# Kernel tuning notes

Hardware: AMD Instinct MI355X
Metric: run time of the kernel (lower is better)

The kernel has to match this reference:

```python
"""Hybrid diffusion / flow-matching backbone: 4 interleaved layers (mLSTM, GLA, retention, mLSTM).

Each layer is one adaLN-modulated, RMSNorm-pre-normalised, SiLU-gated mixer sub-layer that runs over
the concatenation [context prefix ; latent tokens] with shared weights. Context tokens are modulated by
c_ctx and only read context tokens; latent tokens are modulated by c and read all context and latent tokens.
Every recurrent mixer runs a forward and a backward scan with separate gate/decay parameters and sums them.

Inputs : x (BATCH, SEQ, D_MODEL), c (BATCH, D_MODEL), ctx (BATCH, CTX_LEN, D_MODEL), c_ctx (D_MODEL,),
         plus per-layer weights.
Output : (BATCH, SEQ, D_MODEL) latent stream after the final RMSNorm.
"""
import jax
import jax.numpy as jnp
from jax import lax

D_MODEL = 1024
BATCH = 8
SEQ = 4096
DEPTH = 4

GRID_W = 64
CTX_LEN = 256
N_HEADS = 4
D_INNER = 2 * D_MODEL
HEAD_V = D_INNER // N_HEADS
MLSTM_QK = D_MODEL
MLSTM_HEAD_QK = MLSTM_QK // N_HEADS
CONV_K = 3
GLA_KEY = D_MODEL // 2
GLA_HEAD_K = GLA_KEY // N_HEADS
GLA_RANK = 16
GLA_TAU = 16.0
RET_KEY = D_MODEL
RET_HEAD_K = RET_KEY // N_HEADS
ROPE_BASE = 10000.0
CHUNK = 64
NORM_EPS = 1e-6
NEG_INF = -1e30
MIXERS = ('mlstm', 'gla', 'retention')
MLSTM_IN = 2 * MLSTM_QK + 2 * D_INNER + 4 * N_HEADS
GLA_IN = 2 * GLA_KEY + 2 * D_INNER + 2 * GLA_RANK
RET_IN = 2 * RET_KEY + 2 * D_INNER


def rmsnorm(x, w):
    xf = x.astype(jnp.float32)
    y = xf * lax.rsqrt(jnp.mean(xf * xf, axis=-1, keepdims=True) + NORM_EPS)
    return (y * w.astype(jnp.float32)).astype(x.dtype)


def head_norm(y, w, center):
    if center:
        y = y - jnp.mean(y, axis=-1, keepdims=True)
    y = y * lax.rsqrt(jnp.mean(y * y, axis=-1, keepdims=True) + NORM_EPS)
    return y.reshape(y.shape[:2] + (-1,)) * w.astype(jnp.float32)


def flip_parts(t, n_ctx):
    return jnp.concatenate([jnp.flip(t[:, :n_ctx], axis=1), jnp.flip(t[:, n_ctx:], axis=1)], axis=1)


def to_chunks(t):
    b, l = t.shape[:2]
    return jnp.moveaxis(t.reshape((b, l // CHUNK, CHUNK) + t.shape[2:]), 1, 0)


def from_chunks(t):
    t = jnp.moveaxis(t, 0, 1)
    return t.reshape((t.shape[0], -1) + t.shape[3:])


def mlstm_scan(q, k, v, log_i, log_f):
    '''Stabilised chunkwise mLSTM. q, k: (B, L, H, dk); v: (B, L, H, dv); log_i, log_f: (B, L, H).
    C_t = f_t C_{t-1} + i_t v_t k_t^T, n_t = f_t n_{t-1} + i_t k_t, h_t = C_t q_t / max(|n_t.q_t|, 1),
    with i_t = exp(log_i), f_t = exp(log_f) and running-max stabiliser m_t.'''
    b_, _, h_, dk = q.shape
    dv = v.shape[-1]
    tri = jnp.tril(jnp.ones((CHUNK, CHUNK), dtype=bool))

    def step(carry, inp):
        c_st, n_st, m_st = carry
        qc, kc, vc, ic, fc = inp
        ic = ic.transpose(0, 2, 1)
        b = jnp.cumsum(fc.transpose(0, 2, 1), axis=-1)
        d = jnp.where(tri, b[..., :, None] - b[..., None, :] + ic[..., None, :], NEG_INF)
        inter = b + m_st[..., None]
        m_row = jnp.maximum(inter, jnp.max(d, axis=-1))
        s = jnp.einsum('bjhd,blhd->bhjl', qc, kc) * jnp.exp(d - m_row[..., None])
        w_inter = jnp.exp(inter - m_row)
        numer = (jnp.einsum('bhjl,blhv->bjhv', s, vc)
                 + jnp.einsum('bjhd,bhdv->bjhv', qc, c_st) * w_inter.transpose(0, 2, 1)[..., None])
        denom = jnp.sum(s, axis=-1) + jnp.einsum('bjhd,bhd->bhj', qc, n_st) * w_inter
        floor = jnp.maximum(jnp.abs(denom), jnp.exp(-m_row))
        h = numer / floor.transpose(0, 2, 1)[..., None]
        b_end = b[..., -1]
        g = b_end[..., None] - b + ic
        m_new = jnp.maximum(b_end + m_st, jnp.max(g, axis=-1))
        decay = jnp.exp(b_end + m_st - m_new)
        wk = kc * jnp.exp(g - m_new[..., None]).transpose(0, 2, 1)[..., None]
        c_new = decay[..., None, None] * c_st + jnp.einsum('blhd,blhv->bhdv', wk, vc)
        n_new = decay[..., None] * n_st + jnp.sum(wk, axis=1)
        return (c_new, n_new, m_new), h

    init = (jnp.zeros((b_, h_, dk, dv), jnp.float32),
            jnp.zeros((b_, h_, dk), jnp.float32),
            jnp.zeros((b_, h_), jnp.float32))
    _, hs = lax.scan(step, init, (to_chunks(q), to_chunks(k), to_chunks(v), to_chunks(log_i), to_chunks(log_f)))
    return from_chunks(hs)


def decay_scan(q, k, v, log_a):
    '''Chunked gated linear recurrence S_t = diag(a_t) S_{t-1} + k_t^T v_t, o_t = q_t S_t.
    q, k: (B, L, H, dk); v: (B, L, H, dv); log_a: (B, L, H, dk) per key channel (GLA) or
    (B, L, H, 1) one scalar per head (retention).'''
    b_, _, h_, dk = q.shape
    dv = v.shape[-1]
    per_channel = log_a.shape[-1] > 1
    tri = jnp.tril(jnp.ones((CHUNK, CHUNK), dtype=bool))

    def step(s_st, inp):
        qc, kc, vc, ac = inp
        b = jnp.cumsum(ac, axis=1)
        if per_channel:
            rel = jnp.where(tri[None, :, :, None, None], b[:, :, None] - b[:, None], NEG_INF)
            s = jnp.einsum('bjhd,blhd,bjlhd->bhjl', qc, kc, jnp.exp(rel))
        else:
            rel = jnp.where(tri[None, :, :, None], b[:, :, None, :, 0] - b[:, None, :, :, 0], NEG_INF)
            s = jnp.einsum('bjhd,blhd->bhjl', qc, kc) * jnp.exp(rel).transpose(0, 3, 1, 2)
        o = jnp.einsum('bhjl,blhv->bjhv', s, vc) + jnp.einsum('bjhd,bhdv->bjhv', qc * jnp.exp(b), s_st)
        b_end = b[:, -1:]
        s_new = (jnp.exp(b_end[:, 0])[..., None] * s_st
                 + jnp.einsum('blhd,blhv->bhdv', kc * jnp.exp(b_end - b), vc))
        return s_new, o

    init = jnp.zeros((b_, h_, dk, dv), jnp.float32)
    _, os_ = lax.scan(step, init, (to_chunks(q), to_chunks(k), to_chunks(v), to_chunks(log_a)))
    return from_chunks(os_)


def bidirectional(scan_fn, n_ctx, shared, fw, bw):
    out_fw = scan_fn(*shared, *fw)
    out_bw = scan_fn(*[flip_parts(t, n_ctx) for t in shared], *[flip_parts(t, n_ctx) for t in bw])
    return out_fw + flip_parts(out_bw, n_ctx)


def axial_rope(t):
    s, dh = t.shape[1], t.shape[-1]
    quarter = dh // 4
    pos = jnp.arange(s, dtype=jnp.int32)
    row = (pos // GRID_W).astype(jnp.float32)
    col = (pos % GRID_W).astype(jnp.float32)
    inv_freq = ROPE_BASE ** (-jnp.arange(quarter, dtype=jnp.float32) / quarter)

    def rot(u, p):
        ang = p[:, None] * inv_freq[None, :]
        cos = jnp.cos(ang)[None, :, None, :]
        sin = jnp.sin(ang)[None, :, None, :]
        u1, u2 = u[..., :quarter], u[..., quarter:]
        return jnp.concatenate([u1 * cos - u2 * sin, u1 * sin + u2 * cos], axis=-1)

    return jnp.concatenate([rot(t[..., :dh // 2], row), rot(t[..., dh // 2:], col)], axis=-1)


def grid_conv(u_ctx, u_lat, conv_w, conv_b):
    b, s, ch = u_lat.shape
    n_ctx = u_ctx.shape[1]
    rows = s // GRID_W
    lat = lax.conv_general_dilated(u_lat.reshape(b, rows, GRID_W, ch), conv_w[:, :, None, :],
                                   window_strides=(1, 1), padding='SAME',
                                   dimension_numbers=('NHWC', 'HWIO', 'NHWC'),
                                   feature_group_count=ch).reshape(b, s, ch)
    w1 = conv_w[CONV_K // 2]
    pad = jnp.pad(u_ctx, ((0, 0), (CONV_K // 2, CONV_K // 2), (0, 0)))
    ctx_out = sum(pad[:, i:i + n_ctx] * w1[i] for i in range(CONV_K))
    return jnp.concatenate([ctx_out, lat], axis=1) + conv_b


def mlstm_mixer(u, n_ctx, in_w, conv_w, conv_b, gate_b, head_norm_w):
    b, l, _ = u.shape
    p = u @ in_w
    qk, v, z, gates = jnp.split(p, [2 * MLSTM_QK, 2 * MLSTM_QK + D_INNER, 2 * MLSTM_QK + 2 * D_INNER], axis=-1)
    qk = jax.nn.silu(grid_conv(qk[:, :n_ctx], qk[:, n_ctx:], conv_w, conv_b))
    q, k = jnp.split(qk, 2, axis=-1)
    q = q.reshape(b, l, N_HEADS, MLSTM_HEAD_QK).astype(jnp.float32)
    k = k.reshape(b, l, N_HEADS, MLSTM_HEAD_QK).astype(jnp.float32) * (MLSTM_HEAD_QK ** -0.5)
    v = v.reshape(b, l, N_HEADS, HEAD_V).astype(jnp.float32)
    g = gates.astype(jnp.float32) + gate_b.astype(jnp.float32)
    i_fw, f_fw, i_bw, f_bw = jnp.split(g, 4, axis=-1)
    h = bidirectional(mlstm_scan, n_ctx, (q, k, v),
                      (i_fw, jax.nn.log_sigmoid(f_fw)), (i_bw, jax.nn.log_sigmoid(f_bw)))
    h = head_norm(h, head_norm_w, center=True)
    return (h * jax.nn.silu(z.astype(jnp.float32))).astype(u.dtype)


def gla_mixer(u, n_ctx, in_w, gk_w2, gk_b, head_norm_w):
    b, l, _ = u.shape
    p = u @ in_w
    q, k, v, z, lr = jnp.split(p, [GLA_KEY, 2 * GLA_KEY, 2 * GLA_KEY + D_INNER, 2 * GLA_KEY + 2 * D_INNER], axis=-1)
    q = q.reshape(b, l, N_HEADS, GLA_HEAD_K).astype(jnp.float32) * (GLA_HEAD_K ** -0.5)
    k = k.reshape(b, l, N_HEADS, GLA_HEAD_K).astype(jnp.float32)
    v = v.reshape(b, l, N_HEADS, HEAD_V).astype(jnp.float32)
    lr_fw, lr_bw = jnp.split(lr, 2, axis=-1)

    def log_alpha(code, w2, bias):
        pre = jnp.einsum('blr,rk->blk', code, w2).astype(jnp.float32) + bias.astype(jnp.float32)
        return (jax.nn.log_sigmoid(pre) / GLA_TAU).reshape(b, l, N_HEADS, GLA_HEAD_K)

    o = bidirectional(decay_scan, n_ctx, (q, k, v),
                      (log_alpha(lr_fw, gk_w2[0], gk_b[0]),), (log_alpha(lr_bw, gk_w2[1], gk_b[1]),))
    o = head_norm(o, head_norm_w, center=False)
    return (o * jax.nn.silu(z.astype(jnp.float32))).astype(u.dtype)


def retention_mixer(u, n_ctx, in_w, decay_logit, head_norm_w):
    b, l, _ = u.shape
    p = u @ in_w
    q, k, v, z = jnp.split(p, [RET_KEY, 2 * RET_KEY, 2 * RET_KEY + D_INNER], axis=-1)
    q = q.reshape(b, l, N_HEADS, RET_HEAD_K).astype(jnp.float32)
    k = k.reshape(b, l, N_HEADS, RET_HEAD_K).astype(jnp.float32)
    q = jnp.concatenate([q[:, :n_ctx], axial_rope(q[:, n_ctx:])], axis=1)
    k = jnp.concatenate([k[:, :n_ctx], axial_rope(k[:, n_ctx:])], axis=1) * (RET_HEAD_K ** -0.5)
    v = v.reshape(b, l, N_HEADS, HEAD_V).astype(jnp.float32)
    log_gamma = jax.nn.log_sigmoid(decay_logit.astype(jnp.float32))
    la_fw = jnp.broadcast_to(log_gamma[0][None, None, :, None], (b, l, N_HEADS, 1))
    la_bw = jnp.broadcast_to(log_gamma[1][None, None, :, None], (b, l, N_HEADS, 1))
    o = bidirectional(decay_scan, n_ctx, (q, k, v), (la_fw,), (la_bw,))
    o = head_norm(o, head_norm_w, center=True)
    return (o * jax.nn.silu(z.astype(jnp.float32))).astype(u.dtype)


def hybrid_layer(kind, ctx_h, lat_h, c, c_ctx, norm_w, ada_w, ada_b, out_w, mixer_params, last):
    n_ctx = ctx_h.shape[1]
    ada_lat = jax.nn.silu(c) @ ada_w + ada_b
    ada_ctx = jax.nn.silu(c_ctx) @ ada_w + ada_b
    sh_l, sc_l, g_l = jnp.split(ada_lat[:, None, :], 3, axis=-1)
    sh_c, sc_c, g_c = jnp.split(ada_ctx, 3, axis=-1)
    u = jnp.concatenate([rmsnorm(ctx_h, norm_w) * (1 + sc_c) + sh_c,
                         rmsnorm(lat_h, norm_w) * (1 + sc_l) + sh_l], axis=1)
    if kind == 'mlstm':
        y = mlstm_mixer(u, n_ctx, *mixer_params)
    elif kind == 'gla':
        y = gla_mixer(u, n_ctx, *mixer_params)
    else:
        y = retention_mixer(u, n_ctx, *mixer_params)
    lat_h = lat_h + g_l * (y[:, n_ctx:] @ out_w)
    if not last:
        ctx_h = ctx_h + g_c * (y[:, :n_ctx] @ out_w)
    return ctx_h, lat_h


def setup_inputs(seed: int = 0) -> dict:
    key = jax.random.key(seed)
    keys = iter(jax.random.split(key, 64))

    def rnd(shape, std):
        return std * jax.random.normal(next(keys), shape, jnp.float32)

    inputs = {
        'x': rnd((BATCH, SEQ, D_MODEL), 1.0),
        'c': rnd((BATCH, D_MODEL), 1.0),
        'ctx': rnd((BATCH, CTX_LEN, D_MODEL), 1.0),
        'c_ctx': rnd((D_MODEL,), 1.0),
    }
    for i in range(DEPTH):
        kind = MIXERS[i % len(MIXERS)]
        p = 'l%d_' % i
        inputs[p + 'norm_w'] = 1.0 + rnd((D_MODEL,), 0.1)
        inputs[p + 'ada_w'] = rnd((D_MODEL, 3 * D_MODEL), 0.5 * D_MODEL ** -0.5)
        inputs[p + 'ada_b'] = rnd((3 * D_MODEL,), 0.02)
        if kind == 'mlstm':
            inputs[p + 'in_w'] = rnd((D_MODEL, MLSTM_IN), D_MODEL ** -0.5)
            inputs[p + 'conv_w'] = rnd((CONV_K, CONV_K, 2 * MLSTM_QK), 1.0 / CONV_K)
            inputs[p + 'conv_b'] = rnd((2 * MLSTM_QK,), 0.02)
            f_bias = jnp.linspace(3.0, 6.0, N_HEADS, dtype=jnp.float32)
            inputs[p + 'gate_b'] = jnp.concatenate([rnd((N_HEADS,), 0.1), f_bias + rnd((N_HEADS,), 0.1),
                                                    rnd((N_HEADS,), 0.1), f_bias + rnd((N_HEADS,), 0.1)])
        elif kind == 'gla':
            inputs[p + 'in_w'] = rnd((D_MODEL, GLA_IN), D_MODEL ** -0.5)
            inputs[p + 'gk_w2'] = rnd((2, GLA_RANK, GLA_KEY), GLA_RANK ** -0.5)
            inputs[p + 'gk_b'] = rnd((2, GLA_KEY), 0.5)
        else:
            inputs[p + 'in_w'] = rnd((D_MODEL, RET_IN), D_MODEL ** -0.5)
            p_decay = 2.0 ** (-5.0 - jnp.arange(N_HEADS, dtype=jnp.float32))
            inputs[p + 'decay_logit'] = (jnp.log1p(-p_decay) - jnp.log(p_decay))[None, :] + rnd((2, N_HEADS), 0.1)
        inputs[p + 'head_norm_w'] = 1.0 + rnd((D_INNER,), 0.1)
        inputs[p + 'out_w'] = rnd((D_INNER, D_MODEL), D_INNER ** -0.5)
    inputs['final_norm_w'] = 1.0 + rnd((D_MODEL,), 0.1)
    return inputs


def reference(x, c, ctx, c_ctx,
              l0_norm_w, l0_ada_w, l0_ada_b, l0_in_w, l0_conv_w, l0_conv_b, l0_gate_b, l0_head_norm_w, l0_out_w,
              l1_norm_w, l1_ada_w, l1_ada_b, l1_in_w, l1_gk_w2, l1_gk_b, l1_head_norm_w, l1_out_w,
              l2_norm_w, l2_ada_w, l2_ada_b, l2_in_w, l2_decay_logit, l2_head_norm_w, l2_out_w,
              l3_norm_w, l3_ada_w, l3_ada_b, l3_in_w, l3_conv_w, l3_conv_b, l3_gate_b, l3_head_norm_w, l3_out_w,
              final_norm_w):
    layers = (
        ('mlstm', l0_norm_w, l0_ada_w, l0_ada_b, l0_out_w,
         (l0_in_w, l0_conv_w, l0_conv_b, l0_gate_b, l0_head_norm_w)),
        ('gla', l1_norm_w, l1_ada_w, l1_ada_b, l1_out_w,
         (l1_in_w, l1_gk_w2, l1_gk_b, l1_head_norm_w)),
        ('retention', l2_norm_w, l2_ada_w, l2_ada_b, l2_out_w,
         (l2_in_w, l2_decay_logit, l2_head_norm_w)),
        ('mlstm', l3_norm_w, l3_ada_w, l3_ada_b, l3_out_w,
         (l3_in_w, l3_conv_w, l3_conv_b, l3_gate_b, l3_head_norm_w)),
    )
    ctx_h, lat_h = ctx, x
    for i in range(DEPTH):
        kind, norm_w, ada_w, ada_b, out_w, mixer_params = layers[i]
        ctx_h, lat_h = hybrid_layer(kind, ctx_h, lat_h, c, c_ctx, norm_w, ada_w, ada_b, out_w,
                                    mixer_params, last=(i == DEPTH - 1))
    return rmsnorm(lat_h, final_norm_w)
```

## Files before the change

### kernel.hip

```cpp
#include <hip/hip_runtime.h>
#include <hip/hip_cooperative_groups.h>
#include <cstdio>
namespace cg = cooperative_groups;

#define LAS __attribute__((address_space(3)))
#define DI __device__ __forceinline__
typedef unsigned short bf16_t;
typedef short bf16x8 __attribute__((ext_vector_type(8)));
typedef short s16x4 __attribute__((ext_vector_type(4)));
typedef float f32x4 __attribute__((ext_vector_type(4)));
typedef float f32x2 __attribute__((ext_vector_type(2)));
typedef unsigned u32x4 __attribute__((ext_vector_type(4)));
typedef unsigned u32x2 __attribute__((ext_vector_type(2)));
typedef __bf16 bfv2 __attribute__((ext_vector_type(2)));
typedef LAS unsigned char* lds_t;

constexpr int MTOK = 34816, LTOK = 4352, NCHK = 68;
constexpr size_t SZ_BIG = (size_t)MTOK * 2048 * 2;
constexpr size_t OFF_R0 = 0;
constexpr size_t OFF_RO = SZ_BIG;
constexpr size_t OFF_RQ = 2 * SZ_BIG;
constexpr size_t OFF_RK = OFF_RQ + SZ_BIG / 2;
constexpr size_t OFF_RS = OFF_RK + SZ_BIG / 2;
constexpr size_t SZ_S = (size_t)2 * 8 * 4 * 68 * 4096 * 2;
constexpr size_t OFF_HCTX = OFF_RS + SZ_S;
constexpr size_t OFF_WT = OFF_HCTX + (size_t)8 * 256 * 1024 * 4;
constexpr size_t OFF_WO = OFF_WT + (size_t)6144 * 1024 * 2;
constexpr size_t OFF_GATES = OFF_WO + (size_t)1024 * 2048 * 2;
constexpr size_t SZ_SCAL = (size_t)2 * 8 * 4 * LTOK * 4;
constexpr size_t OFF_SA = OFF_GATES + (size_t)MTOK * 32 * 4;
constexpr size_t OFF_SC = OFF_SA + SZ_SCAL;
constexpr size_t OFF_SR = OFF_SC + SZ_SCAL;
constexpr size_t OFF_SF = OFF_SR + SZ_SCAL;
constexpr size_t OFF_SK = OFF_SF + SZ_SCAL;
constexpr size_t OFF_RSUM = OFF_SK + SZ_SCAL;
constexpr size_t OFF_DECS = OFF_RSUM + SZ_SCAL;
constexpr size_t OFF_DEC = OFF_DECS + 32768;
constexpr size_t OFF_ADA = OFF_DEC + (size_t)2 * 8 * 4 * 68 * 128 * 4;
constexpr size_t OFF_OCB = OFF_ADA + (size_t)4 * 9 * 3072 * 4;
constexpr size_t OFF_TAB = OFF_OCB + (size_t)8 * 256 * 2048 * 2;
constexpr size_t OFF_BAR = OFF_TAB + 4096;
constexpr size_t OFF_STATS = OFF_BAR + 16384;
constexpr size_t WS_END = OFF_STATS + (size_t)MTOK * 4 * 8;
constexpr int LDS_BYTES = 147456;

#ifndef REP_GEMM
#define REP_GEMM 1
#endif
#ifndef REP_SCAN
#define REP_SCAN 1
#endif
#ifndef REP_P3
#define REP_P3 1
#endif
#ifndef REP_SYNC
#define REP_SYNC 0
#endif
#ifndef REP_P1F
#define REP_P1F 1
#endif
#ifndef REP_P1
#define REP_P1 1
#endif
struct Params { const float* in[38]; float* out; unsigned char* ws; };

DI int otid() { int t = threadIdx.x; asm volatile("" : "+v"(t)); return t; }
DI int obid() { int t = blockIdx.x; asm volatile("" : "+s"(t)); return t; }
struct PP { float* out; unsigned char* ws; };
DI PP launder(const Params& p) { PP q; q.out = p.out; q.ws = p.ws; asm volatile("" : "+s"(q.out), "+s"(q.ws)); return q; }
DI PP launder(const PP& p) { PP q = p; asm volatile("" : "+s"(q.out), "+s"(q.ws)); return q; }
DI const float* tin(const PP& p, int i) { return ((const float* const*)(p.ws + OFF_TAB))[i]; }
DI float bf2f(unsigned b) { return __uint_as_float(b << 16); }
DI unsigned pack2(float a, float b) { f32x2 f = {a, b}; bfv2 r = __builtin_convertvector(f, bfv2); return __builtin_bit_cast(unsigned, r); }
DI bf16_t f2bf(float a) { return (bf16_t)(pack2(a, 0.f) & 0xffffu); }
DI float lo_f(unsigned w) { return __uint_as_float(w << 16); }
DI float hi_f(unsigned w) { return __uint_as_float(w & 0xffff0000u); }
DI float siluf(float v) { return v / (1.f + __expf(-v)); }
DI float logsig(float x) { return fminf(x, 0.f) - __logf(1.f + __expf(-fabsf(x))); }
DI int lbase(int l) { return l == 0 ? 4 : (l == 1 ? 13 : (l == 2 ? 21 : 28)); }
DI int lkind(int l) { return l == 1 ? 1 : (l == 2 ? 2 : 0); }
DI float shx(float v, int mask, int lane) { return __int_as_float(__builtin_amdgcn_ds_bpermute((lane ^ mask) << 2, __float_as_int(v))); }
DI float shup(float v, int o, int lane) { return __int_as_float(__builtin_amdgcn_ds_bpermute((lane - o) << 2, __float_as_int(v))); }
DI float wsum(float v, int lane) {
#pragma unroll
    for (int o = 32; o >= 1; o >>= 1) v += shx(v, o, lane);
    return v; }
DI float* hrow(const PP& p, int row) {
    const int b = row / LTOK, t = row - b * LTOK;
    return t < 256 ? (float*)(p.ws + OFF_HCTX) + (size_t)(b * 256 + t) * 1024 : p.out + (size_t)(b * 4096 + t - 256) * 1024;
}

#define XB_TMO      128
#define XB_XCNT(j)  (256  + 64 * (j))
#define XB_XSUB(j)  (1280 + 64 * (j))
#define XB_XGEN(j)  (2304 + 64 * (j))
#define XB_TOP      3328
#define XB_TOPGEN   3392
#define XCD_BAR_WORDS 3456
#define XB_SPIN_CAP (1u << 22)
DI unsigned xb_ld(unsigned* p)              { return __hip_atomic_load(p, __ATOMIC_RELAXED, __HIP_MEMORY_SCOPE_AGENT); }
DI unsigned xb_add(unsigned* p, unsigned v) { return __hip_atomic_fetch_add(p, v, __ATOMIC_RELAXED, __HIP_MEMORY_SCOPE_AGENT); }
DI unsigned xb_xcc_id() { return (unsigned)__builtin_amdgcn_s_getreg((3 << 11) | 20) & 0xFu; }
#define XB_SPIN(cond, bar) do { unsigned _sp = 0; while (cond) { __builtin_amdgcn_s_sleep(1); \
    if ((++_sp & 255u) == 0u) { if (xb_ld(&(bar)[XB_TMO])) break; if (_sp > XB_SPIN_CAP) { atomicAdd(&(bar)[XB_TMO], 1u); break; } } } } while (0)
struct XcdBarrier { unsigned* bar; unsigned x; volatile LAS unsigned* st; };
DI XcdBarrier xcd_barrier_post(unsigned* bar, volatile LAS unsigned* st) {
    XcdBarrier b; b.bar = bar; b.x = xb_xcc_id(); b.st = st;
    if (threadIdx.x == 0) (void)xb_add(&bar[XB_XCNT(b.x)], 1u);
    return b;
}
DI void xcd_barrier_complete(unsigned* bar, unsigned x, unsigned& nloc, unsigned& nx) {
    const unsigned G = gridDim.x * gridDim.y * gridDim.z;
    unsigned sum, cnt, mine, sp = 0u;
    for (;;) {
        sum = 0u; cnt = 0u; mine = 0u;
#pragma unroll
        for (unsigned j = 0; j < 16; ++j) { const unsigned c = xb_ld(&bar[XB_XCNT(j)]); sum += c; cnt += (c > 0u) ? 1u : 0u; mine = (j == x) ? c : mine; }
        if (sum == G) break;
        __builtin_amdgcn_s_sleep(1);
        if ((++sp & 255u) == 0u) { if (xb_ld(&bar[XB_TMO])) break; if (sp > XB_SPIN_CAP) { atomicAdd(&bar[XB_TMO], 1u); break; } }
    }
    nloc = mine > 0u ? mine : 1u; nx = cnt > 0u ? cnt : 1u;
}
DI void xcd_barrier(const Params& pin, lds_t lds) {
    const PP p = launder(pin);
    XcdBarrier b; b.bar = (unsigned*)(p.ws + OFF_BAR); b.st = (volatile LAS unsigned*)(lds + LDS_BYTES - 16);
    asm volatile("s_waitcnt vmcnt(0)" ::: "memory");
    __syncthreads();
    if (threadIdx.x == 0) {
        unsigned* bar = b.bar; b.x = xb_xcc_id();
        __builtin_amdgcn_s_waitcnt(0);
        unsigned nloc = b.st[0], nx = b.st[1];
        if (nloc == 0u) { xcd_barrier_complete(bar, b.x, nloc, nx); b.st[0] = nloc; b.st[1] = nx; }
        const unsigned old = xb_add(&bar[XB_XSUB(b.x)], 1u);
        const unsigned gen = old / nloc;
        if (old + 1u == (gen + 1u) * nloc) {
            __builtin_amdgcn_fence(__ATOMIC_RELEASE, "agent");
            asm volatile("s_waitcnt vmcnt(0)" ::: "memory");
            const unsigned og = xb_add(&bar[XB_TOP], 1u);
            const unsigned tg = og / nx;
            if (og + 1u == (tg + 1u) * nx) xb_add(&bar[XB_TOPGEN], 1u);
            else XB_SPIN(xb_ld(&bar[XB_TOPGEN]) == tg, bar);
            __builtin_amdgcn_fence(__ATOMIC_ACQUIRE, "agent");
            xb_add(&bar[XB_XGEN(b.x)], 1u);
            asm volatile("s_waitcnt vmcnt(0)" ::: "memory");
        } else {
            XB_SPIN(xb_ld(&bar[XB_XGEN(b.x)]) == gen, bar);
            __builtin_amdgcn_fence(__ATOMIC_ACQUIRE, "agent");
            asm volatile("s_waitcnt vmcnt(0)" ::: "memory");
        }
    }
    __syncthreads();
}

#define MFMA16(a, b, c) __builtin_amdgcn_mfma_f32_16x16x32_bf16((a), (b), (c), 0, 0, 0)

namespace pg8 {
constexpr int BM = 256, BK = 64, HALF = 128, HTB = HALF * BK * 2, NXCD = 8, WGM = 8;
DI int lds_byte(int r, int c) { const int st = (r >> 4) * 2 + (c >> 5), rr = r & 15, cc = c & 31, ob = rr * 64 + cc * 2; return st * 1024 + (ob ^ (((ob >> 9) & 1) << 5)); }
DI void stage_rc(int b, int& R, int& C) { const int st = b / 1024, sb = b % 1024, swz = sb ^ (((sb >> 9) & 1) << 5); R = (st >> 1) * 16 + swz / 64; C = (st & 1) * 32 + (swz % 64) / 2; }
DI int perm32(int rho) { const int n = rho >> 4, i = rho & 15; return 8 * (i >> 2) + 4 * n + (i & 3); }
struct Unit { int pm, pn; };
struct Gemm { const bf16_t* A; const bf16_t* Bt; int M, N, K; };
struct StaticOrder {
    int nM, nN, nwg, G, c;
    DI void init(int M, int N, int G_, int c_) { nM = M / BM; nN = N / BM; nwg = nM * nN; G = G_; c = c_; }
    DI bool next(int i, Unit& u) const {
        const long L = (long)i * G + c; if (L >= nwg) return false;
        int wgid = (int)L; { const int q = nwg / NXCD, r = nwg % NXCD, xcd = wgid % NXCD, off = wgid / NXCD; wgid = (xcd < r ? xcd * (q + 1) : r * (q + 1) + (xcd - r) * q) + off; }
        const int nig = WGM * nN, gid = wgid / nig, fm = gid * WGM, gsz = (nM - fm) < WGM ? (nM - fm) : WGM;
        u.pm = fm + ((wgid % nig) % gsz); u.pn = (wgid % nig) / gsz; return true;
    }
};

template <class Epi>
DI void gemm_phase(lds_t lds, const Gemm g, const StaticOrder& S, const Epi& E) {
    const int tid = otid(), wid = __builtin_amdgcn_readfirstlane(tid >> 6), lane = tid & 63, wr = wid >> 2, wc = wid & 3, fr = lane & 15, fq = lane >> 4;
    const int K = g.K, nt = K / BK;
    unsigned voffA[2], voffB[2];
#pragma unroll
    for (int i = 0; i < 2; ++i) { int R, C; stage_rc(tid * 16 + i * 8192, R, C); const int Rb = Epi::PERM ? ((R & ~31) + perm32(R & 31)) : R;
        voffA[i] = (unsigned)(R * K + C) * 2u; voffB[i] = (unsigned)(Rb * K + C) * 2u; }
    const size_t kstep = (size_t)(BK * 2);
    const size_t hstep = (size_t)HALF * K * 2;
    const size_t tstep = 2 * hstep;
    const unsigned ldsw = (unsigned)wid * 1024u;
    const int aoff = lds_byte(wr * 64 + fr, fq * 8), boff = lds_byte(wc * 32 + fr, fq * 8);
#define PG8_SA(b, h) (((b) * 2 + (h)) * HTB)
#define PG8_SB(b, h) ((4 + (b) * 2 + (h)) * HTB)
#define PG8_STAGE(bufoff, gbase, voff) do { _Pragma("unroll") for (int _i = 0; _i < 2; ++_i) \
        __builtin_amdgcn_global_load_lds((const unsigned*)((const char*)(gbase) + (voff)[_i]), (LAS unsigned*)(lds + (bufoff) + ldsw + _i * 8192), 16, 0, 0); } while (0)
#define PG8_LDA(dst, b, h) do { _Pragma("unroll") for (int m = 0; m < 4; ++m) _Pragma("unroll") for (int k = 0; k < 2; ++k) dst[m][k] = *(const LAS bf16x8*)(lds + PG8_SA(b, h) + aoff + m * 2048 + k * 1024); } while (0)
#define PG8_LDB(dst, b, h) do { _Pragma("unroll") for (int n = 0; n < 2; ++n) _Pragma("unroll") for (int k = 0; k < 2; ++k) dst[n][k] = *(const LAS bf16x8*)(lds + PG8_SB(b, h) + boff + n * 2048 + k * 1024); } while (0)
#define PG8_MMA(ai, bj, At, Bt) do { __builtin_amdgcn_s_setprio(1); _Pragma("unroll") for (int m = 0; m < 4; ++m) _Pragma("unroll") for (int n = 0; n < 2; ++n) _Pragma("unroll") for (int k = 0; k < 2; ++k) \
        acc[ai][bj][m][n] = __builtin_amdgcn_mfma_f32_16x16x32_bf16(Bt[n][k], At[m][k], acc[ai][bj][m][n], 0, 0, 0); __builtin_amdgcn_s_setprio(0); } while (0)
#define PG8_WAIT_V(n) asm volatile("s_waitcnt vmcnt(" #n ")" ::: "memory")
#define PG8_WAIT_L(n) asm volatile("s_waitcnt lgkmcnt(" #n ")" ::: "memory")
#define PG8_BAR __builtin_amdgcn_s_barrier()
#define PG8_SCHED __builtin_amdgcn_sched_barrier(0)
    Unit cur, nxt; int ui = 0;
    if (!S.next(0, cur)) return;
    f32x4 acc[2][2][4][2];
#pragma unroll
    for (int a = 0; a < 2; ++a)
#pragma unroll
        for (int b = 0; b < 2; ++b)
#pragma unroll
            for (int m = 0; m < 4; ++m)
#pragma unroll
                for (int n = 0; n < 2; ++n) acc[a][b][m][n] = (f32x4){0.f, 0.f, 0.f, 0.f};
    bf16x8 At[4][2], B0[2][2], B1[2][2];
    const char* cA = (const char*)g.A + (size_t)cur.pm * tstep; const char* cB = (const char*)g.Bt + (size_t)cur.pn * tstep;
    PG8_STAGE(PG8_SB(0, 0), cB, voffB); PG8_STAGE(PG8_SA(0, 0), cA, voffA); PG8_STAGE(PG8_SB(0, 1), cB + hstep, voffB); PG8_STAGE(PG8_SA(0, 1), cA + hstep, voffA);
    if (wr == 1) PG8_BAR;
    PG8_WAIT_V(4); PG8_BAR;
    PG8_STAGE(PG8_SB(1, 0), cB + kstep, voffB); PG8_STAGE(PG8_SA(1, 0), cA + kstep, voffA); PG8_STAGE(PG8_SB(1, 1), cB + hstep + kstep, voffB);
    PG8_WAIT_V(6); PG8_BAR;
    for (;;) {
        const bool has_next = S.next(ui + 1, nxt);
        const char* nA = has_next ? (const char*)g.A + (size_t)nxt.pm * tstep : cA; const char* nB = has_next ? (const char*)g.Bt + (size_t)nxt.pn * tstep : cB;
        for (int t = 0; t < nt; t += 2) {
            const bool last = (t == nt - 2);
            const char* a1 = cA + (size_t)(t + 1) * kstep;
            const char* a2 = last ? nA : cA + (size_t)(t + 2) * kstep; const char* b2 = last ? nB : cB + (size_t)(t + 2) * kstep;
            const char* a3 = a2 + kstep; const char* b3 = b2 + kstep;
            PG8_LDB(B0, 0, 0); PG8_SCHED; PG8_LDA(At, 0, 0); PG8_STAGE(PG8_SA(1, 1), a1 + hstep, voffA);
            PG8_WAIT_L(8); PG8_BAR; PG8_WAIT_L(0); PG8_MMA(0, 0, At, B0); PG8_BAR; PG8_SCHED;
            PG8_LDB(B1, 0, 1); PG8_STAGE(PG8_SB(0, 0), b2, voffB);
            PG8_BAR; PG8_WAIT_L(0); PG8_MMA(0, 1, At, B1); PG8_BAR;
            PG8_LDA(At, 0, 1); PG8_STAGE(PG8_SA(0, 0), a2, voffA);
            PG8_BAR; PG8_WAIT_L(0); PG8_MMA(1, 0, At, B0); PG8_BAR; PG8_SCHED;
            PG8_STAGE(PG8_SB(0, 1), b2 + hstep, voffB);
            PG8_WAIT_V(6); PG8_BAR; PG8_MMA(1, 1, At, B1); PG8_BAR;
            PG8_LDB(B0, 1, 0); PG8_SCHED; PG8_LDA(At, 1, 0); PG8_STAGE(PG8_SA(0, 1), a2 + hstep, voffA);
            PG8_WAIT_L(8); PG8_BAR; PG8_WAIT_L(0); PG8_MMA(0, 0, At, B0); PG8_BAR; PG8_SCHED;
            PG8_LDB(B1, 1, 1); PG8_STAGE(PG8_SB(1, 0), b3, voffB);
            PG8_BAR; PG8_WAIT_L(0); PG8_MMA(0, 1, At, B1); PG8_BAR;
            PG8_LDA(At, 1, 1); PG8_STAGE(PG8_SA(1, 0), a3, voffA);
            PG8_BAR; PG8_WAIT_L(0); PG8_MMA(1, 0, At, B0); PG8_BAR; PG8_SCHED;
            PG8_STAGE(PG8_SB(1, 1), b3 + hstep, voffB);
            PG8_WAIT_V(6); PG8_BAR; PG8_MMA(1, 1, At, B1); PG8_BAR;
        }
        E(acc, cur, wr, wc, fr, fq);
        if (!has_next) break;
#pragma unroll
        for (int a = 0; a < 2; ++a)
#pragma unroll
            for (int b = 0; b < 2; ++b)
#pragma unroll
                for (int m = 0; m < 4; ++m)
#pragma unroll
                    for (int n = 0; n < 2; ++n) acc[a][b][m][n] = (f32x4){0.f, 0.f, 0.f, 0.f};
        cur = nxt; cA = nA; cB = nB; ++ui;
    }
    PG8_WAIT_V(0);
    if (wr == 0) PG8_BAR;
    PG8_BAR;
#undef PG8_SA
#undef PG8_SB
#undef PG8_STAGE
#undef PG8_LDA
#undef PG8_LDB
#undef PG8_MMA
#undef PG8_WAIT_V
#undef PG8_WAIT_L
#undef PG8_BAR
#undef PG8_SCHED
}

struct EpiBf16 {
    static constexpr bool PERM = true;
    bf16_t* O; int ldc;
    DI void operator()(const f32x4 (&acc)[2][2][4][2], const Unit& u, int wr, int wc, int fr, int fq) const {
        const int row0 = u.pm * BM + wr * 64 + fr, col0 = u.pn * BM + wc * 32 + 8 * fq;
#pragma unroll
        for (int ai = 0; ai < 2; ++ai)
#pragma unroll
            for (int m = 0; m < 4; ++m) { bf16_t* rowp = O + (size_t)(row0 + ai * HALF + m * 16) * ldc + col0;
#pragma unroll
                for (int bj = 0; bj < 2; ++bj) { const f32x4 v0 = acc[ai][bj][m][0], v1 = acc[ai][bj][m][1];
                    u32x4 w; w.x = pack2(v0[0], v0[1]); w.y = pack2(v0[2], v0[3]); w.z = pack2(v1[0], v1[1]); w.w = pack2(v1[2], v1[3]);
                    *(u32x4*)(rowp + bj * HALF) = w; } }
    }
};
struct EpiRes {
    static constexpr bool PERM = false;
    float* out; float* hctx; const float* ada_l; int last;
    DI void operator()(const f32x4 (&acc)[2][2][4][2], const Unit& u, int wr, int wc, int fr, int fq) const {
        const int b = u.pm / 17, tt = u.pm % 17;
        float* base; const float* g;
        if (tt == 0) { if (last) return; base = hctx + (size_t)b * 256 * 1024; g = ada_l + 8 * 3072 + 2048; }
        else { base = out + ((size_t)b * 4096 + (size_t)(tt - 1) * 256) * 1024; g = ada_l + b * 3072 + 2048; }
        const int col0 = u.pn * BM + wc * 32 + 4 * fq;
        f32x4 gv[2][2];
#pragma unroll
        for (int bj = 0; bj < 2; ++bj)
#pragma unroll
            for (int n = 0; n < 2; ++n) gv[bj][n] = *(const f32x4*)(g + col0 + bj * HALF + n * 16);
#pragma unroll
        for (int ai = 0; ai < 2; ++ai)
#pragma unroll
            for (int m = 0; m < 4; ++m) { float* rowp = base + (size_t)(wr * 64 + fr + ai * HALF + m * 16) * 1024 + col0;
#pragma unroll
                for (int bj = 0; bj < 2; ++bj)
#pragma unroll
                    for (int n = 0; n < 2; ++n) { f32x4* q = (f32x4*)(rowp + bj * HALF + n * 16); *q = *q + gv[bj][n] * acc[ai][bj][m][n]; } }
    }
};
struct EpiGate {
    static constexpr bool PERM = true;
    bf16_t* O; const bf16_t* OCB; const f32x2* stats; const float* hw;
    DI void operator()(const f32x4 (&acc)[2][2][4][2], const Unit& u, int wr, int wc, int fr, int fq) const {
        const int row0 = u.pm * BM + wr * 64 + fr, col0 = u.pn * BM + wc * 32 + 8 * fq;
        const int b = u.pm / 17, tt = u.pm % 17;
#pragma unroll
        for (int ai = 0; ai < 2; ++ai)
#pragma unroll
            for (int m = 0; m < 4; ++m) { const int row = row0 + ai * HALF + m * 16;
#pragma unroll
                for (int bj = 0; bj < 2; ++bj) { const int col = col0 + bj * HALF;
                    bf16_t* op = O + (size_t)row * 2048 + col;
                    const u32x4 ov = *(const u32x4*)op;
                    float o[8] = {lo_f(ov.x), hi_f(ov.x), lo_f(ov.y), hi_f(ov.y), lo_f(ov.z), hi_f(ov.z), lo_f(ov.w), hi_f(ov.w)};
                    if (tt == 0) { const u32x4 cv = *(const u32x4*)(OCB + (size_t)(b * 256 + (row - u.pm * BM)) * 2048 + col);
                        o[0] += lo_f(cv.x); o[1] += hi_f(cv.x); o[2] += lo_f(cv.y); o[3] += hi_f(cv.y); o[4] += lo_f(cv.z); o[5] += hi_f(cv.z); o[6] += lo_f(cv.w); o[7] += hi_f(cv.w); }
                    const f32x2 st = stats[(size_t)row * 4 + (col >> 9)];
                    const f32x4 w0 = *(const f32x4*)(hw + col), w1 = *(const f32x4*)(hw + col + 4);
                    const f32x4 z0 = acc[ai][bj][m][0], z1 = acc[ai][bj][m][1];
                    float y[8];
#pragma unroll
                    for (int e = 0; e < 4; ++e) { y[e] = (o[e] - st.x) * st.y * w0[e] * siluf(z0[e]); y[4 + e] = (o[4 + e] - st.x) * st.y * w1[e] * siluf(z1[e]); }
                    u32x4 w; w.x = pack2(y[0], y[1]); w.y = pack2(y[2], y[3]); w.z = pack2(y[4], y[5]); w.w = pack2(y[6], y[7]);
                    *(u32x4*)op = w; } }
    }
};
}

DI void phase0(const Params& p, lds_t lds) {
    const int tid = otid(), bid = obid(), G = gridDim.x;
    { const f32x4* x4 = (const f32x4*)p.in[0]; f32x4* o4 = (f32x4*)p.out; const size_t n = (size_t)8 * 4096 * 1024 / 4;
      const size_t st_ = (size_t)G * 512;
      for (size_t i = (size_t)bid * 512 + tid; i < n; i += 4 * st_) {
          const size_t i1 = i + st_ < n ? i + st_ : i, i2 = i + 2 * st_ < n ? i + 2 * st_ : i, i3 = i + 3 * st_ < n ? i + 3 * st_ : i;
          const f32x4 a0 = x4[i], a1 = x4[i1], a2 = x4[i2], a3 = x4[i3]; o4[i] = a0; o4[i1] = a1; o4[i2] = a2; o4[i3] = a3; }
      const f32x4* c4 = (const f32x4*)p.in[2]; f32x4* h4 = (f32x4*)(p.ws + OFF_HCTX); const size_t m = (size_t)8 * 256 * 1024 / 4;
      for (size_t i = (size_t)bid * 512 + tid; i < m; i += (size_t)G * 512) h4[i] = c4[i]; }
    if (tid == 0) {
#pragma unroll
        for (int i = 0; i < 38; ++i) ((const float**)(p.ws + OFF_TAB))[i] = p.in[i]; }
    LAS float* sc = (LAS float*)lds;
    LAS float* red = sc + 9 * 1024;
    float* ada = (float*)(p.ws + OFF_ADA);
    bool loaded = false;
    for (int it = bid; it < 192; it += G) {
        if (!loaded) { for (int i = tid; i < 9 * 1024; i += 512) { const float v = i < 8192 ? p.in[1][i] : p.in[3][i - 8192]; sc[i] = siluf(v); } __syncthreads(); loaded = true; }
        const int l = it / 48, cb = it % 48, cl = tid & 63, kp = tid >> 6, col = cb * 64 + cl;
        const float* aw = l == 0 ? p.in[5] : (l == 1 ? p.in[14] : (l == 2 ? p.in[22] : p.in[29])); const float* ab = l == 0 ? p.in[6] : (l == 1 ? p.in[15] : (l == 2 ? p.in[23] : p.in[30]));
        float acc[9];
#pragma unroll
        for (int i = 0; i < 9; ++i) acc[i] = 0.f;
        for (int k = kp * 128; k < kp * 128 + 128; ++k) { const float w = aw[(size_t)k * 3072 + col];
#pragma unroll
            for (int i = 0; i < 9; ++i) acc[i] += sc[i * 1024 + k] * w; }
#pragma unroll
        for (int i = 0; i < 9; ++i) red[(kp * 9 + i) * 64 + cl] = acc[i];
        __syncthreads();
        for (int o = tid; o < 9 * 64; o += 512) { const int i = o >> 6, c = o & 63; float s = 0.f; for (int q = 0; q < 8; ++q) s += red[(q * 9 + i) * 64 + c];
            ada[(size_t)(l * 9 + i) * 3072 + cb * 64 + c] = s + ab[cb * 64 + c]; }
        __syncthreads();
    }
}

DI void transpose_tile(const float* src, int ldsrc, int r0, int c0, bf16_t* dst, int lddst, lds_t lds) {
    LAS float* t = (LAS float*)lds;
    const int tid = otid(), rr = tid >> 3, cs = (tid & 7) * 8;
    const f32x4 a = *(const f32x4*)(src + (size_t)(r0 + rr) * ldsrc + c0 + cs), b = *(const f32x4*)(src + (size_t)(r0 + rr) * ldsrc + c0 + cs + 4);
#pragma unroll
    for (int e = 0; e < 4; ++e) { t[rr * 65 + cs + e] = a[e]; t[rr * 65 + cs + 4 + e] = b[e]; }
    __syncthreads();
    const int c = tid >> 3, rs = (tid & 7) * 8;
    u32x4 w; w.x = pack2(t[(rs + 0) * 65 + c], t[(rs + 1) * 65 + c]); w.y = pack2(t[(rs + 2) * 65 + c], t[(rs + 3) * 65 + c]);
    w.z = pack2(t[(rs + 4) * 65 + c], t[(rs + 5) * 65 + c]); w.w = pack2(t[(rs + 6) * 65 + c], t[(rs + 7) * 65 + c]);
    *(u32x4*)(dst + (size_t)(c0 + c) * lddst + r0 + rs) = w;
    __syncthreads();
}

template <int NG, int STATS>
DI void p1_rows(const PP& pin, lds_t lds, int l, bf16_t* U, const float* inw, int ldin, int goff, const float* gate_b) {
    const PP p = launder(pin);
    const int tid = otid(), wid = tid >> 6, lane = tid & 63;
    LAS float* wT = (LAS float*)lds;
    if (NG > 0) {
        for (int idx = tid; idx < 1024 * NG / 4; idx += 512) { const int k = idx / (NG / 4), n4 = (idx % (NG / 4)) * 4;
            const f32x4 w = *(const f32x4*)(inw + (size_t)k * ldin + goff + n4);
            wT[(n4 + 0) * 1024 + k] = w[0]; wT[(n4 + 1) * 1024 + k] = w[1]; wT[(n4 + 2) * 1024 + k] = w[2]; wT[(n4 + 3) * 1024 + k] = w[3]; }
        __syncthreads();
    }
    const float* nw = tin(p, lbase(l)); const float* ada = (const float*)(p.ws + OFF_ADA) + (size_t)l * 9 * 3072;
    float* gates = (float*)(p.ws + OFF_GATES);
    f32x4 nw4[4];
#pragma unroll
    for (int i = 0; i < 4; ++i) nw4[i] = *(const f32x4*)(nw + lane * 4 + 256 * i);
    auto proc = [&](int row, f32x4 (&x)[4]) {
        const int b = row / LTOK, t = row - b * LTOK; const float* ad = ada + (t < 256 ? 8 : b) * 3072;
        float ss = 0.f;
#pragma unroll
        for (int i = 0; i < 4; ++i) ss += x[i][0] * x[i][0] + x[i][1] * x[i][1] + x[i][2] * x[i][2] + x[i][3] * x[i][3];
        ss = wsum(ss, lane); const float rstd = rsqrtf(ss * (1.f / 1024.f) + 1e-6f);
#pragma unroll
        for (int i = 0; i < 4; ++i) { const f32x4 sh = *(const f32x4*)(ad + lane * 4 + 256 * i), scl = *(const f32x4*)(ad + 1024 + lane * 4 + 256 * i);
            x[i] = x[i] * rstd * nw4[i] * (scl + 1.f) + sh;
            u32x2 w; w.x = pack2(x[i][0], x[i][1]); w.y = pack2(x[i][2], x[i][3]);
            *(u32x2*)(U + (size_t)row * 1024 + lane * 4 + 256 * i) = w; }
        if (NG > 0) {
            float v[NG > 0 ? NG : 1];
#pragma unroll
            for (int n = 0; n < NG; ++n) { float sacc = 0.f;
#pragma unroll
                for (int i = 0; i < 4; ++i) { const f32x4 w = *(const LAS f32x4*)(wT + n * 1024 + lane * 4 + 256 * i); sacc += x[i][0] * w[0] + x[i][1] * w[1] + x[i][2] * w[2] + x[i][3] * w[3]; }
                v[n] = sacc; }
#pragma unroll
            for (int k = 0; k < 6; ++k) { const int m = 32 >> k; const int hf = NG >> (k + 1);
                if (hf >= 1) { const bool up = (lane & m) != 0;
#pragma unroll
                    for (int i = 0; i < hf; ++i) { const float keep = up ? v[hf + i] : v[i], send = up ? v[i] : v[hf + i]; v[i] = keep + shx(send, m, lane); } }
                else v[0] += shx(v[0], m, lane);
            }
            const int sh_ = NG == 32 ? 1 : 2, n = lane >> sh_;
            if ((lane & ((1 << sh_) - 1)) == 0) gates[(size_t)row * 32 + n] = v[0] + (gate_b ? gate_b[n] : 0.f);
        }
    };
    const int stride = gridDim.x * 8;
    for (int rowa = blockIdx.x * 8 + wid; rowa < MTOK; rowa += 2 * stride) {
        const int rowb = rowa + stride; const bool hb = rowb < MTOK;
        const float* hpa = hrow(p, rowa); const float* hpb = hrow(p, hb ? rowb : rowa);
        f32x4 xa[4], xb[4];
#pragma unroll
        for (int i = 0; i < 4; ++i) { xa[i] = *(const f32x4*)(hpa + lane * 4 + 256 * i); xb[i] = *(const f32x4*)(hpb + lane * 4 + 256 * i); }
        proc(rowa, xa);
        if (hb) proc(rowb, xb);
    }
}

DI void phase_p1(const Params& pin, lds_t lds, int l, bool full) {
    const PP p = launder(pin);
    const int kind = lkind(l), lb = lbase(l);
    const float* inw = tin(p, lb + 3);
    const int ldin = kind == 0 ? 6160 : (kind == 1 ? 5152 : 6144), nmain = kind == 1 ? 5120 : 6144;
    if (full) {
        bf16_t* WT = (bf16_t*)(p.ws + OFF_WT); bf16_t* WO = (bf16_t*)(p.ws + OFF_WO);
        const float* ow = tin(p, lb + (kind == 0 ? 8 : (kind == 1 ? 7 : 6)));
        const int nt_in = 16 * (nmain / 64), nt_all = nt_in + 32 * 16;
        for (int it = blockIdx.x; it < nt_all; it += gridDim.x) {
            if (it < nt_in) { const int rt = it % 16, ct = it / 16; transpose_tile(inw, ldin, rt * 64, ct * 64, WT, 1024, lds); }
            else { const int j = it - nt_in, rt = j % 32, ct = j / 32; transpose_tile(ow, 1024, rt * 64, ct * 64, WO, 2048, lds); }
        }
        bf16_t* U = (bf16_t*)(p.ws + OFF_RQ);
        if (kind == 0) p1_rows<16, 0>(p, lds, l, U, inw, ldin, 6144, tin(p, lb + 6));
        else if (kind == 1) p1_rows<32, 0>(p, lds, l, U, inw, ldin, 5120, nullptr);
        else p1_rows<0, 0>(p, lds, l, U, inw, ldin, 0, nullptr);
    } else {
        p1_rows<0, 0>(p, lds, l, (bf16_t*)(p.ws + OFF_RQ), inw, ldin, 0, nullptr);
    }
}

DI int chunk_of(int dir, int s) { return dir == 0 ? s : (s < 4 ? 3 - s : 71 - s); }

DI void mlstm_chain(const Params& pin, lds_t lds, int b, int h) {
    const PP p = launder(pin);
    const int tid = otid(), wid = tid >> 6, lane = tid & 63;
    LAS float* btok = (LAS float*)lds;
    LAS float* ctok = btok + 2 * LTOK;
    LAS float* ptok = ctok + 2 * LTOK;
    LAS float* Bc = ptok + 2 * LTOK;
    LAS float* PMc = Bc + 136;
    LAS float* Mst = PMc + 136;
    const float* gates = (const float*)(p.ws + OFF_GATES);
    for (int q = wid; q < 136; q += 8) {
        const int dir = q / 68, c = q % 68;
        const int tk = c * 64 + (dir ? 63 - lane : lane);
        const float* gr = gates + (size_t)(b * LTOK + tk) * 32 + dir * 8 + h;
        const float gi = gr[0], lf = logsig(gr[4]);
        float bc = lf;
#pragma unroll
        for (int o = 1; o < 64; o <<= 1) { const float t = shup(bc, o, lane); if (lane >= o) bc += t; }
        const float cc = gi - bc; float pm = cc;
#pragma unroll
        for (int o = 1; o < 64; o <<= 1) { const float t = shup(pm, o, lane); if (lane >= o) pm = fmaxf(pm, t); }
        btok[dir * LTOK + tk] = bc; ctok[dir * LTOK + tk] = cc; ptok[dir * LTOK + tk] = pm;
        if (lane == 63) { Bc[q] = bc; PMc[q] = pm; }
    }
    __syncthreads();
    if (tid < 2) { float m = 0.f; for (int s = 0; s < 68; ++s) { const int c = chunk_of(tid, s); Mst[tid * 68 + c] = m; m = Bc[tid * 68 + c] + fmaxf(m, PMc[tid * 68 + c]); } }
    __syncthreads();
    float* SA = (float*)(p.ws + OFF_SA); float* SC = (float*)(p.ws + OFF_SC); float* SR = (float*)(p.ws + OFF_SR);
    float* SF = (float*)(p.ws + OFF_SF); float* SK = (float*)(p.ws + OFF_SK); float* DECS = (float*)(p.ws + OFF_DECS);
    for (int idx = tid; idx < 2 * LTOK; idx += 512) {
        const int dir = idx / LTOK, tk = idx - dir * LTOK, c = tk >> 6;
        const float mst = Mst[dir * 68 + c], pm = ptok[idx], cc = ctok[idx], bb = btok[idx];
        const float mx = fmaxf(mst, pm), mxe = fmaxf(mst, PMc[dir * 68 + c]);
        const size_t si = (size_t)((dir * 8 + b) * 4 + h) * LTOK + tk;
        SA[si] = -mx; SC[si] = cc; SR[si] = __expf(mst - mx); SF[si] = __expf(-mx - bb); SK[si] = __expf(cc - mxe);
    }
    if (tid < 136) { const int dir = tid / 68, c = tid % 68; const float mst = Mst[tid]; DECS[((dir * 8 + b) * 4 + h) * 68 + c] = __expf(mst - fmaxf(mst, PMc[tid])); }
    __syncthreads();
}

template <int DK, int kind>
DI void phase_p3(const Params& pin, lds_t lds, int l) {
    const PP p = launder(pin);
    constexpr int QSTR = DK * 2 + 16;
    const int tid = otid(), wid = tid >> 6, lane = tid & 63, fr = lane & 15, fq = lane >> 4;
    lds_t Qt = lds, Kt = lds + 64 * QSTR, Kh = lds + 128 * QSTR;
    LAS float* misc = (LAS float*)(lds + 192 * QSTR);
    LAS float* fA = misc; LAS float* fC = misc + 128; LAS float* rsl = misc + 256;
    LAS float* code = misc + 512;
    LAS float* Bc = misc + 512 + 1024;
    LAS float* tot = Bc + 64 * 128;
    const bf16_t* QK = (const bf16_t*)(p.ws + OFF_RO);
    bf16_t* Qs = (bf16_t*)(p.ws + OFF_RQ); bf16_t* KTg = (bf16_t*)(p.ws + OFF_RK); bf16_t* Sg = (bf16_t*)(p.ws + OFF_RS);
    float* SA = (float*)(p.ws + OFF_SA); float* SC = (float*)(p.ws + OFF_SC); float* SR = (float*)(p.ws + OFF_SR);
    float* SK = (float*)(p.ws + OFF_SK); float* RSUM = (float*)(p.ws + OFF_RSUM); float* DECS = (float*)(p.ws + OFF_DECS); float* DEC = (float*)(p.ws + OFF_DEC);
    const int lb = lbase(l);
    for (int it = blockIdx.x; it < 8 * 68 * 4; it += gridDim.x) {
        const int h = it & 3, c = (it >> 2) % 68, b = it / (4 * 68);
        const int row0 = b * LTOK + c * 64;
        const int npass = (kind == 1) ? 2 : 1;
        for (int pass = 0; pass < npass; ++pass) {
            if (kind == 0) {
                const float* cw = tin(p, lb + 4); const float* cbias = tin(p, lb + 5);
                if (tid < 128) { const int dir = tid >> 6, jj = tid & 63; const size_t si = (size_t)((dir * 8 + b) * 4 + h) * LTOK + c * 64 + jj; fA[tid] = SA[si]; fC[tid] = SC[si]; }
                const int pc = tid & 63, x0 = (tid >> 6) * 8, which = pc >> 5, cc0 = (pc & 31) * 8, col = which * 1024 + h * 256 + cc0;
                float acc[8][8];
                { const f32x4 b0 = *(const f32x4*)(cbias + col), b1 = *(const f32x4*)(cbias + col + 4);
#pragma unroll
                  for (int xo = 0; xo < 8; ++xo)
#pragma unroll
                      for (int e = 0; e < 4; ++e) { acc[xo][e] = b0[e]; acc[xo][4 + e] = b1[e]; } }
#pragma unroll
                for (int dy = 0; dy < 3; ++dy) {
                    const int yy = c - 4 + dy - 1;
                    const bool rowok = c >= 4 ? (yy >= 0 && yy < 64) : (dy == 1);
                    if (rowok) {
                        float w[3][8];
#pragma unroll
                        for (int dx = 0; dx < 3; ++dx) { const f32x4 w0 = *(const f32x4*)(cw + (dy * 3 + dx) * 2048 + col), w1 = *(const f32x4*)(cw + (dy * 3 + dx) * 2048 + col + 4);
#pragma unroll
                            for (int e = 0; e < 4; ++e) { w[dx][e] = w0[e]; w[dx][4 + e] = w1[e]; } }
                        const int rbase = c >= 4 ? (b * LTOK + 256 + yy * 64) : (b * LTOK + c * 64);
                        const int lo = c >= 4 ? 0 : -(c * 64), hi = c >= 4 ? 64 : 256 - c * 64;
#pragma unroll
                        for (int xi = -1; xi <= 8; ++xi) {
                            const int x = x0 + xi;
                            u32x4 v = {0u, 0u, 0u, 0u};
                            if (x >= lo && x < hi) v = *(const u32x4*)(QK + (size_t)(rbase + x) * 2048 + col);
                            const float f[8] = {lo_f(v.x), hi_f(v.x), lo_f(v.y), hi_f(v.y), lo_f(v.z), hi_f(v.z), lo_f(v.w), hi_f(v.w)};
#pragma unroll
                            for (int dx = 0; dx < 3; ++dx) { const int xo = xi + 1 - dx;
                                if (xo >= 0 && xo < 8) {
#pragma unroll
                                    for (int e = 0; e < 8; ++e) acc[xo][e] += f[e] * w[dx][e]; } }
                        }
                    }
                }
                const float sc = which ? 0.0625f : 1.f;
#pragma unroll
                for (int xo = 0; xo < 8; ++xo) {
                    float y[8];
#pragma unroll
                    for (int e = 0; e < 8; ++e) y[e] = siluf(acc[xo][e]) * sc;
                    u32x4 w; w.x = pack2(y[0], y[1]); w.y = pack2(y[2], y[3]); w.z = pack2(y[4], y[5]); w.w = pack2(y[6], y[7]);
                    *(LAS u32x4*)((which ? Kt : Qt) + (x0 + xo) * QSTR + cc0 * 2) = w;
                }
            } else if (kind == 2) {
                const float* dl = tin(p, lb + 4);
                if (tid < 128) { const int dir = tid >> 6, jj = tid & 63; const float lg = logsig(dl[dir * 4 + h]); const float fj = (float)jj;
                    fA[tid] = dir == 0 ? fj * lg : -fj * lg; fC[tid] = dir == 0 ? -fj * lg : fj * lg;
                    const size_t si = (size_t)((dir * 8 + b) * 4 + h) * LTOK + c * 64 + jj;
                    SR[si] = dir == 0 ? __expf((fj + 1.f) * lg) : __expf((64.f - fj) * lg);
                    SK[si] = dir == 0 ? __expf((63.f - fj) * lg) : __expf(fj * lg);
                    if (jj == 0) DECS[((dir * 8 + b) * 4 + h) * 68 + c] = __expf(64.f * lg); }
                const int j = tid >> 3, g = tid & 7;
#pragma unroll
                for (int half = 0; half < 2; ++half) {
                    const float pos = half == 0 ? (float)(c - 4) : (float)j;
                    float cs[8], sn[8];
#pragma unroll
                    for (int e = 0; e < 8; ++e) { const int i = g * 8 + e; const float f = exp2f(-(float)i * (13.287712379549449f / 64.f));
                        float rev = pos * f * 0.15915494309189535f; rev -= rintf(rev);
                        cs[e] = c >= 4 ? __builtin_amdgcn_cosf(rev) : 1.f; sn[e] = c >= 4 ? __builtin_amdgcn_sinf(rev) : 0.f; }
#pragma unroll
                    for (int which = 0; which < 2; ++which) {
                        const int col = which * 1024 + h * 256 + half * 128 + g * 8;
                        const u32x4 v1 = *(const u32x4*)(QK + (size_t)(row0 + j) * 2048 + col), v2 = *(const u32x4*)(QK + (size_t)(row0 + j) * 2048 + col + 64);
                        float x1[8] = {lo_f(v1.x), hi_f(v1.x), lo_f(v1.y), hi_f(v1.y), lo_f(v1.z), hi_f(v1.z), lo_f(v1.w), hi_f(v1.w)};
                        float x2[8] = {lo_f(v2.x), hi_f(v2.x), lo_f(v2.y), hi_f(v2.y), lo_f(v2.z), hi_f(v2.z), lo_f(v2.w), hi_f(v2.w)};
                        float o1[8], o2[8]; const float sc = which ? 0.0625f : 1.f;
#pragma unroll
                        for (int e = 0; e < 8; ++e) { o1[e] = (x1[e] * cs[e] - x2[e] * sn[e]) * sc; o2[e] = (x1[e] * sn[e] + x2[e] * cs[e]) * sc; }
                        u32x4 w1, w2; w1.x = pack2(o1[0], o1[1]); w1.y = pack2(o1[2], o1[3]); w1.z = pack2(o1[4], o1[5]); w1.w = pack2(o1[6], o1[7]);
                        w2.x = pack2(o2[0], o2[1]); w2.y = pack2(o2[2], o2[3]); w2.z = pack2(o2[4], o2[5]); w2.w = pack2(o2[6], o2[7]);
                        lds_t dst = (which ? Kt : Qt) + j * QSTR + (half * 128 + g * 8) * 2;
                        *(LAS u32x4*)dst = w1; *(LAS u32x4*)(dst + 128) = w2;
                    }
                }
            } else {
                const int dir = pass;
                const float* gates = (const float*)(p.ws + OFF_GATES);
                const float* w2 = tin(p, lb + 4) + (size_t)dir * 16 * 512; const float* gb = tin(p, lb + 5) + dir * 512;
                for (int idx = tid; idx < 1024; idx += 512) { const int ll = idx >> 4, r = idx & 15; code[idx] = gates[(size_t)(row0 + ll) * 32 + dir * 16 + r]; }
                if (tid < 128) { fA[tid] = 0.f; fC[tid] = 0.f; }
                __syncthreads();
                const int d = tid & 127, g = tid >> 7;
                float wr_[16];
#pragma unroll
                for (int r = 0; r < 16; ++r) wr_[r] = w2[r * 512 + h * 128 + d];
                const float bias = gb[h * 128 + d];
                float run = 0.f;
                for (int q = 0; q < 16; ++q) { const int pp = g * 16 + q, ll = dir ? 63 - pp : pp; float pre = bias;
#pragma unroll
                    for (int r = 0; r < 16; ++r) pre += code[ll * 16 + r] * wr_[r];
                    run += logsig(pre) * (1.f / 16.f); Bc[pp * 128 + d] = run; }
                tot[g * 128 + d] = run;
                __syncthreads();
                float off = 0.f, bend = 0.f;
#pragma unroll
                for (int gg = 0; gg < 4; ++gg) { const float t = tot[gg * 128 + d]; if (gg < g) off += t; bend += t; }
                for (int q = 0; q < 16; ++q) { const int pp = g * 16 + q, ll = dir ? 63 - pp : pp; const float bf = Bc[pp * 128 + d] + off;
                    const float qv = bf2f(QK[(size_t)(row0 + ll) * 1024 + h * 128 + d]), kv = bf2f(QK[(size_t)(row0 + ll) * 1024 + 512 + h * 128 + d]);
                    *(LAS bf16_t*)(Qt + ll * QSTR + d * 2) = f2bf(qv * 0.08838834764831845f * __expf(bf));
                    *(LAS bf16_t*)(Kt + ll * QSTR + d * 2) = f2bf(kv * __expf(-bf));
                    *(LAS bf16_t*)(Kh + ll * QSTR + d * 2) = f2bf(kv * __expf(bend - bf)); }
                if (g == 0) DEC[(size_t)(((dir * 8 + b) * 4 + h) * 68 + c) * 128 + d] = __expf(bend);
            }
            __syncthreads();
            {
                const int rb = wid & 3, cbp = wid >> 2;
                f32x4 a0 = {0.f, 0.f, 0.f, 0.f}, a1 = {0.f, 0.f, 0.f, 0.f};
#pragma unroll
                for (int kk = 0; kk < DK / 32; ++kk) {
                    const bf16x8 A = *(const LAS bf16x8*)(Qt + (16 * rb + fr) * QSTR + kk * 64 + fq * 16);
                    const bf16x8 B0 = *(const LAS bf16x8*)(Kt + (32 * cbp + fr) * QSTR + kk * 64 + fq * 16);
                    const bf16x8 B1 = *(const LAS bf16x8*)(Kt + (32 * cbp + 16 + fr) * QSTR + kk * 64 + fq * 16);
                    a0 = MFMA16(A, B0, a0); a1 = MFMA16(A, B1, a1);
                }
                for (int dd = (kind == 1 ? pass : 0); dd < (kind == 1 ? pass + 1 : 2); ++dd) {
                    bf16_t* St = Sg + (size_t)(((dd * 8 + b) * 4 + h) * 68 + c) * 4096;
                    float rs[4] = {0.f, 0.f, 0.f, 0.f};
#pragma unroll
                    for (int t = 0; t < 2; ++t) { const int ll = 32 * cbp + 16 * t + fr; const float cl = fC[dd * 64 + ll];
#pragma unroll
                        for (int i = 0; i < 4; ++i) { const int j = 16 * rb + 4 * fq + i; const bool ok = dd == 0 ? (ll <= j) : (ll >= j);
                            const float a = t == 0 ? a0[i] : a1[i];
                            const float v = ok ? (kind == 1 ? a : a * __expf(fA[dd * 64 + j] + cl)) : 0.f;
                            const bf16_t hb = f2bf(v); St[j * 64 + ll] = hb; rs[i] += bf2f(hb); } }
                    if (kind == 0) {
#pragma unroll
                        for (int i = 0; i < 4; ++i) { float s = rs[i]; s += shx(s, 1, lane); s += shx(s, 2, lane); s += shx(s, 4, lane); s += shx(s, 8, lane);
                            if (fr == 0) rsl[(dd * 2 + cbp) * 64 + 16 * rb + 4 * fq + i] = s; }
                    }
                }
            }
            if (kind != 1) {
#pragma unroll
                for (int i = 0; i < 4; ++i) { const int pi = tid + 512 * i, j = pi >> 5, d8 = pi & 31;
                    *(u32x4*)(Qs + (size_t)(row0 + j) * 1024 + h * 256 + d8 * 8) = *(const LAS u32x4*)(Qt + j * QSTR + d8 * 16); }
            } else {
#pragma unroll
                for (int i = 0; i < 2; ++i) { const int pi = tid + 512 * i, j = pi >> 4, d8 = pi & 15;
                    *(u32x4*)(Qs + (size_t)pass * MTOK * 512 + (size_t)(row0 + j) * 512 + h * 128 + d8 * 8) = *(const LAS u32x4*)(Qt + j * QSTR + d8 * 16); }
            }
            {
                lds_t Ksrc = kind == 1 ? Kh : Kt;
                bf16_t* KTt = KTg + (size_t)((kind == 1 ? ((pass * 8 + b) * 4 + h) : (b * 4 + h)) * 68 + c) * (DK * 64);
#pragma unroll
                for (int i = 0; i < DK / 64; ++i) { const int pi = tid + 512 * i, d = pi >> 3, l8 = pi & 7;
                    unsigned x[8];
#pragma unroll
                    for (int e = 0; e < 8; ++e) x[e] = *(const LAS bf16_t*)(Ksrc + (l8 * 8 + e) * QSTR + d * 2);
                    u32x4 w; w.x = x[0] | (x[1] << 16); w.y = x[2] | (x[3] << 16); w.z = x[4] | (x[5] << 16); w.w = x[6] | (x[7] << 16);
                    *(u32x4*)(KTt + d * 64 + l8 * 8) = w; }
            }
            __syncthreads();
            if (kind == 0 && tid < 128) { const int dir = tid >> 6, jj = tid & 63;
                RSUM[(size_t)((dir * 8 + b) * 4 + h) * LTOK + c * 64 + jj] = rsl[(dir * 2) * 64 + jj] + rsl[(dir * 2 + 1) * 64 + jj]; }
        }
    }
}

template <int DK>
struct ScanState { f32x4 st[DK / 16]; float nreg; };

template <int DK>
DI void scan_steps(const Params& pin, lds_t lds, int kind, int item, int s_lo, int s_hi, ScanState<DK>& S) {
    const PP p = launder(pin);
    constexpr int QSTR = DK * 2 + 16, NT = DK / 16;
    const int tid = otid(), wid = tid >> 6, lane = tid & 63, fr = lane & 15, fq = lane >> 4;
    const int xcd = item & 7, slot = item >> 3, bh = xcd * 4 + (slot >> 3), sub = slot & 7, dir = sub >> 2, vs = sub & 3, b = bh >> 2, h = bh & 3;
    lds_t Ql = lds, KTl = lds + 64 * QSTR, VTl = KTl + DK * 144, Sl = VTl + 128 * 144;
    LAS float* misc = (LAS float*)(Sl + 64 * 144);
    LAS float* rl = misc; LAS float* rsl = misc + 64; LAS float* fll = misc + 128; LAS float* qnl = misc + 192; LAS float* decl = misc + 256;
    LAS float* nl = misc + 384;
    const bf16_t* Qg = (const bf16_t*)(p.ws + OFF_RQ) + (kind == 1 ? (size_t)dir * MTOK * 512 : 0);
    const int ldq = kind == 1 ? 512 : 1024;
    const bf16_t* KTg = (const bf16_t*)(p.ws + OFF_RK); const bf16_t* VT = (const bf16_t*)(p.ws + OFF_R0); const bf16_t* Sg = (const bf16_t*)(p.ws + OFF_RS);
    const float* SR = (const float*)(p.ws + OFF_SR); const float* SF = (const float*)(p.ws + OFF_SF); const float* SK = (const float*)(p.ws + OFF_SK);
    const float* RSUM = (const float*)(p.ws + OFF_RSUM); const float* DECS = (const float*)(p.ws + OFF_DECS); const float* DEC = (const float*)(p.ws + OFF_DEC);
    bf16_t* Og = (bf16_t*)(p.ws + OFF_RO); bf16_t* OCB = (bf16_t*)(p.ws + OFF_OCB);
    const int dbh = (dir * 8 + b) * 4 + h;
    u32x4 pq[DK / 64], pk[DK / 64], pv[2], ps; float pks = 1.f;
    float prq[DK / 64], prs = 0.f, pfl = 1.f, pdec = 1.f, pdsc = 1.f;
#pragma unroll
    for (int i = 0; i < DK / 64; ++i) prq[i] = 1.f;
    const int l8 = tid & 7;
    const unsigned voffQ = (unsigned)((tid / (DK / 8)) * ldq + (tid % (DK / 8)) * 8) * 2u, voffT = (unsigned)tid * 16u, voffV = (unsigned)((tid >> 3) * MTOK + l8 * 8) * 2u;
#define SCAN_ISSUE(sn) do { \
        const int c_ = chunk_of(dir, (sn)), row0_ = b * LTOK + c_ * 64; const size_t sidx_ = (size_t)dbh * LTOK + c_ * 64; \
        const char* qb_ = (const char*)(Qg + (size_t)row0_ * ldq + h * DK); \
        _Pragma("unroll") for (int i = 0; i < DK / 64; ++i) pq[i] = *(const u32x4*)(qb_ + (size_t)i * (4096 / DK) * ldq * 2 + voffQ); \
        const char* kb_ = (const char*)(KTg + (size_t)((kind == 1 ? dbh : (b * 4 + h)) * 68 + c_) * (DK * 64)); \
        _Pragma("unroll") for (int i = 0; i < DK / 64; ++i) pk[i] = *(const u32x4*)(kb_ + i * 8192 + voffT); \
        if (kind != 1 && tid < 64) pks = SK[sidx_ + tid]; \
        const char* vb_ = (const char*)(VT + (size_t)(h * 512 + vs * 128) * MTOK + row0_); \
        _Pragma("unroll") for (int i = 0; i < 2; ++i) pv[i] = *(const u32x4*)(vb_ + (size_t)i * 64 * MTOK * 2 + voffV); \
        ps = *(const u32x4*)((const char*)(Sg + (size_t)(dbh * 68 + c_) * 4096) + voffT); \
        if (kind != 1) { _Pragma("unroll") for (int i = 0; i < DK / 64; ++i) prq[i] = SR[sidx_ + (tid + 512 * i) / (DK / 8)]; } \
        if (kind == 0 && tid < 64) { prs = RSUM[sidx_ + tid]; pfl = SF[sidx_ + tid]; } \
        if (kind == 1 && tid < 128) pdec = DEC[(size_t)(dbh * 68 + c_) * 128 + tid]; \
        if (kind != 1) pdsc = DECS[dbh * 68 + c_]; \
    } while (0)
    SCAN_ISSUE(s_lo);
    for (int s = s_lo; s < s_hi; ++s) {
        const int c = chunk_of(dir, s), row0 = b * LTOK + c * 64, par = s & 1;
        {
#pragma unroll
            for (int i = 0; i < DK / 64; ++i) { const int pi = tid + 512 * i, j = pi / (DK / 8), d8 = pi % (DK / 8);
                u32x4 v = pq[i];
                if (kind != 1) { const float r = prq[i]; v.x = pack2(lo_f(v.x) * r, hi_f(v.x) * r); v.y = pack2(lo_f(v.y) * r, hi_f(v.y) * r); v.z = pack2(lo_f(v.z) * r, hi_f(v.z) * r); v.w = pack2(lo_f(v.w) * r, hi_f(v.w) * r); }
                *(LAS u32x4*)(Ql + j * QSTR + d8 * 16) = v; }
#pragma unroll
            for (int i = 0; i < DK / 64; ++i) { const int pi = tid + 512 * i, d = pi >> 3;
                *(LAS u32x4*)(KTl + d * 144 + l8 * 16) = pk[i]; }
#pragma unroll
            for (int i = 0; i < 2; ++i) { const int pi = tid + 512 * i, vr = pi >> 3; *(LAS u32x4*)(VTl + vr * 144 + l8 * 16) = pv[i]; }
            *(LAS u32x4*)(Sl + (tid >> 3) * 144 + l8 * 16) = ps;
            if (kind == 0 && tid < 64) { rsl[tid] = prs; fll[tid] = pfl; }
            if (kind != 1 && tid < 64) rl[tid] = pks;
            if (kind == 1 && tid < 128) decl[tid] = pdec;
        }
        const float dsc = pdsc;
        __syncthreads();
        u32x2 oo[4];
        if (s >= 36) {
#pragma unroll
            for (int rb = 0; rb < 4; ++rb) oo[rb] = *(const u32x2*)(Og + (size_t)(row0 + 16 * rb + fr) * 2048 + h * 512 + vs * 128 + 16 * wid + 4 * fq); }
        if (s + 1 < s_hi) SCAN_ISSUE(s + 1);
        if (kind == 0) {
            { const int j = tid >> 3, part = tid & 7; float a = 0.f;
#pragma unroll
              for (int q = 0; q < 4; ++q) { const u32x4 v = *(const LAS u32x4*)(Ql + j * QSTR + (part * 32 + q * 8) * 2);
                  const f32x4 n0 = *(const LAS f32x4*)(nl + par * 256 + part * 32 + q * 8), n1 = *(const LAS f32x4*)(nl + par * 256 + part * 32 + q * 8 + 4);
                  a += lo_f(v.x) * n0[0] + hi_f(v.x) * n0[1] + lo_f(v.y) * n0[2] + hi_f(v.y) * n0[3] + lo_f(v.z) * n1[0] + hi_f(v.z) * n1[1] + lo_f(v.w) * n1[2] + hi_f(v.w) * n1[3]; }
              a += shx(a, 1, lane); a += shx(a, 2, lane); a += shx(a, 4, lane);
              if (part == 0) qnl[j] = a; }
            if (tid < DK) { float sum = 0.f;
#pragma unroll
                for (int q = 0; q < 8; ++q) { const u32x4 v = *(const LAS u32x4*)(KTl + tid * 144 + q * 16);
                    const f32x4 c0 = *(const LAS f32x4*)(rl + q * 8), c1 = *(const LAS f32x4*)(rl + q * 8 + 4);
                    sum += lo_f(v.x) * c0[0] + hi_f(v.x) * c0[1] + lo_f(v.y) * c0[2] + hi_f(v.y) * c0[3] + lo_f(v.z) * c1[0] + hi_f(v.z) * c1[1] + lo_f(v.w) * c1[2] + hi_f(v.w) * c1[3]; }
                S.nreg = dsc * S.nreg + sum; nl[(par ^ 1) * 256 + tid] = S.nreg; }
            __syncthreads();
        }
        bf16x8 bv[2];
#pragma unroll
        for (int ks = 0; ks < 2; ++ks) bv[ks] = *(const LAS bf16x8*)(VTl + (16 * wid + fr) * 144 + ks * 64 + fq * 16);
        f32x4 ax[4];
#pragma unroll
        for (int rb = 0; rb < 4; ++rb) ax[rb] = (f32x4){0.f, 0.f, 0.f, 0.f};
#pragma unroll
        for (int kk = 0; kk < DK / 32; ++kk) {
            u32x4 sw; sw.x = pack2(S.st[2 * kk][0], S.st[2 * kk][1]); sw.y = pack2(S.st[2 * kk][2], S.st[2 * kk][3]);
            sw.z = pack2(S.st[2 * kk + 1][0], S.st[2 * kk + 1][1]); sw.w = pack2(S.st[2 * kk + 1][2], S.st[2 * kk + 1][3]);
            const bf16x8 sf = __builtin_bit_cast(bf16x8, sw);
#pragma unroll
            for (int rb = 0; rb < 4; ++rb) {
                const u32x2 q0 = *(const LAS u32x2*)(Ql + (16 * rb + fr) * QSTR + (32 * kk + 4 * fq) * 2);
                const u32x2 q1 = *(const LAS u32x2*)(Ql + (16 * rb + fr) * QSTR + (32 * kk + 16 + 4 * fq) * 2);
                u32x4 qw; qw.x = q0.x; qw.y = q0.y; qw.z = q1.x; qw.w = q1.y;
                ax[rb] = MFMA16(sf, __builtin_bit_cast(bf16x8, qw), ax[rb]);
            }
        }
#pragma unroll
        for (int ks = 0; ks < 2; ++ks)
#pragma unroll
            for (int rb = 0; rb < 4; ++rb) { const bf16x8 sa = *(const LAS bf16x8*)(Sl + (16 * rb + fr) * 144 + ks * 64 + fq * 16); ax[rb] = MFMA16(bv[ks], sa, ax[rb]); }
        const bool to_cb = (dir == 1) && (s < 4);
#pragma unroll
        for (int rb = 0; rb < 4; ++rb) { const int j = 16 * rb + fr;
            f32x4 v = ax[rb];
            if (kind == 0) { const float den = rsl[j] + qnl[j]; const float inv = 1.f / fmaxf(fabsf(den), fll[j]); v = v * inv; }
            bf16_t* dst = to_cb ? OCB + (size_t)(b * 256 + c * 64 + j) * 2048 : Og + (size_t)(row0 + j) * 2048;
            dst += h * 512 + vs * 128 + 16 * wid + 4 * fq;
            if (s >= 36) { const u32x2 o = oo[rb]; v[0] += lo_f(o.x); v[1] += hi_f(o.x); v[2] += lo_f(o.y); v[3] += hi_f(o.y); }
            u32x2 w; w.x = pack2(v[0], v[1]); w.y = pack2(v[2], v[3]); *(u32x2*)dst = w; }
        bf16x8 bvs[2];
#pragma unroll
        for (int ks = 0; ks < 2; ++ks) {
            if (kind != 1) { const f32x4 c0 = *(const LAS f32x4*)(rl + 32 * ks + 8 * fq), c1 = *(const LAS f32x4*)(rl + 32 * ks + 8 * fq + 4);
                const u32x4 v = __builtin_bit_cast(u32x4, bv[ks]); u32x4 w;
                w.x = pack2(lo_f(v.x) * c0[0], hi_f(v.x) * c0[1]); w.y = pack2(lo_f(v.y) * c0[2], hi_f(v.y) * c0[3]);
                w.z = pack2(lo_f(v.z) * c1[0], hi_f(v.z) * c1[1]); w.w = pack2(lo_f(v.w) * c1[2], hi_f(v.w) * c1[3]);
                bvs[ks] = __builtin_bit_cast(bf16x8, w); }
            else bvs[ks] = bv[ks];
        }
#pragma unroll
        for (int t = 0; t < NT; ++t) {
            f32x4 d4 = {dsc, dsc, dsc, dsc};
            if (kind == 1) d4 = *(const LAS f32x4*)(decl + 16 * t + 4 * fq);
            f32x4 stv = S.st[t] * d4;
#pragma unroll
            for (int ks = 0; ks < 2; ++ks) { const bf16x8 ka = *(const LAS bf16x8*)(KTl + (16 * t + fr) * 144 + ks * 64 + fq * 16); stv = MFMA16(ka, bvs[ks], stv); }
            S.st[t] = stv;
        }
        __syncthreads();
    }
}

template <int DK>
DI void phase_scan(const Params& p, lds_t lds, int kind) {
    const int G = gridDim.x, nround = (256 + G - 1) / G;
    for (int rd = 0; rd < nround; ++rd) {
        const int item = rd * G + blockIdx.x; const bool valid = item < 256;
        ScanState<DK> S;
#pragma unroll
        for (int t = 0; t < DK / 16; ++t) S.st[t] = (f32x4){0.f, 0.f, 0.f, 0.f};
        S.nreg = 0.f;
        if (valid) {
            LAS float* nl = (LAS float*)(lds + 64 * (DK * 2 + 16) + DK * 144 + 128 * 144 + 64 * 144) + 384;
            nl[otid()] = 0.f;
            __syncthreads();
            scan_steps<DK>(p, lds, kind, item, 0, 36, S);
        }
        xcd_barrier(p, lds);
        if (valid) scan_steps<DK>(p, lds, kind, item, 36, 68, S);
    }
}

DI void phase_p5(const Params& pin, int l) {
    const PP p = launder(pin);
    const int kind = lkind(l), lb = lbase(l);
    const int tid = otid(), wid = tid >> 6, lane = tid & 63;
    const float* hw = tin(p, lb + (kind == 0 ? 7 : (kind == 1 ? 6 : 5)));
    bf16_t* Og = (bf16_t*)(p.ws + OFF_RO); const bf16_t* Z = (const bf16_t*)(p.ws + OFF_R0); const bf16_t* OCB = (const bf16_t*)(p.ws + OFF_OCB);
    const bool center = kind != 1;
    auto proc = [&](int row, const u32x4 (&ovv)[4], const u32x4 (&zvv)[4]) {
        const int b = row / LTOK, t = row - b * LTOK;
#pragma unroll
        for (int h = 0; h < 4; ++h) {
            const int col = h * 512 + lane * 8;
            const u32x4 ov = ovv[h];
            float o[8] = {lo_f(ov.x), hi_f(ov.x), lo_f(ov.y), hi_f(ov.y), lo_f(ov.z), hi_f(ov.z), lo_f(ov.w), hi_f(ov.w)};
            if (t < 256) { const u32x4 cv = *(const u32x4*)(OCB + (size_t)(b * 256 + t) * 2048 + col);
                o[0] += lo_f(cv.x); o[1] += hi_f(cv.x); o[2] += lo_f(cv.y); o[3] += hi_f(cv.y); o[4] += lo_f(cv.z); o[5] += hi_f(cv.z); o[6] += lo_f(cv.w); o[7] += hi_f(cv.w); }
            float mean = 0.f;
            if (center) { float sm = 0.f;
#pragma unroll
                for (int e = 0; e < 8; ++e) sm += o[e];
                mean = wsum(sm, lane) * (1.f / 512.f); }
            float q = 0.f;
#pragma unroll
            for (int e = 0; e < 8; ++e) { o[e] -= mean; q += o[e] * o[e]; }
            const float rstd = rsqrtf(wsum(q, lane) * (1.f / 512.f) + 1e-6f);
            const u32x4 zv = zvv[h];
            const float z[8] = {lo_f(zv.x), hi_f(zv.x), lo_f(zv.y), hi_f(zv.y), lo_f(zv.z), hi_f(zv.z), lo_f(zv.w), hi_f(zv.w)};
            const f32x4 w0 = *(const f32x4*)(hw + col), w1 = *(const f32x4*)(hw + col + 4);
            float y[8];
#pragma unroll
            for (int e = 0; e < 8; ++e) y[e] = o[e] * rstd * (e < 4 ? w0[e] : w1[e - 4]) * siluf(z[e]);
            u32x4 w; w.x = pack2(y[0], y[1]); w.y = pack2(y[2], y[3]); w.z = pack2(y[4], y[5]); w.w = pack2(y[6], y[7]);
            *(u32x4*)(Og + (size_t)row * 2048 + col) = w;
        }
    };
    const int stride = gridDim.x * 8;
    for (int rowa = blockIdx.x * 8 + wid; rowa < MTOK; rowa += 2 * stride) {
        const int rowb0 = rowa + stride; const bool hb = rowb0 < MTOK; const int rowb = hb ? rowb0 : rowa;
        u32x4 oa[4], za[4], ob[4], zb[4];
#pragma unroll
        for (int h = 0; h < 4; ++h) { const int col = h * 512 + lane * 8;
            oa[h] = *(const u32x4*)(Og + (size_t)rowa * 2048 + col); za[h] = *(const u32x4*)(Z + (size_t)rowa * 2048 + col);
            ob[h] = *(const u32x4*)(Og + (size_t)rowb * 2048 + col); zb[h] = *(const u32x4*)(Z + (size_t)rowb * 2048 + col); }
        proc(rowa, oa, za);
        if (hb) proc(rowb, ob, zb);
    }
}

DI void phase_final(const Params& pin) {
    const PP p = launder(pin);
    const int tid = otid(), wid = tid >> 6, lane = tid & 63;
    const float* nw = tin(p, 37);
    f32x4 nw4[4];
#pragma unroll
    for (int i = 0; i < 4; ++i) nw4[i] = *(const f32x4*)(nw + lane * 4 + 256 * i);
    const int stride = gridDim.x * 8, NR = 8 * 4096;
    for (int rowa = blockIdx.x * 8 + wid; rowa < NR; rowa += 2 * stride) {
        const int rowb0 = rowa + stride; const bool hb = rowb0 < NR; const int rowb = hb ? rowb0 : rowa;
        float* hpa = p.out + (size_t)rowa * 1024; float* hpb = p.out + (size_t)rowb * 1024;
        f32x4 xa[4], xb[4]; float sa = 0.f, sb = 0.f;
#pragma unroll
        for (int i = 0; i < 4; ++i) { xa[i] = *(const f32x4*)(hpa + lane * 4 + 256 * i); xb[i] = *(const f32x4*)(hpb + lane * 4 + 256 * i); }
#pragma unroll
        for (int i = 0; i < 4; ++i) { sa += xa[i][0] * xa[i][0] + xa[i][1] * xa[i][1] + xa[i][2] * xa[i][2] + xa[i][3] * xa[i][3]; sb += xb[i][0] * xb[i][0] + xb[i][1] * xb[i][1] + xb[i][2] * xb[i][2] + xb[i][3] * xb[i][3]; }
        sa = wsum(sa, lane); sb = wsum(sb, lane);
        const float ra = rsqrtf(sa * (1.f / 1024.f) + 1e-6f), rb = rsqrtf(sb * (1.f / 1024.f) + 1e-6f);
#pragma unroll
        for (int i = 0; i < 4; ++i) { *(f32x4*)(hpa + lane * 4 + 256 * i) = xa[i] * ra * nw4[i]; if (hb) *(f32x4*)(hpb + lane * 4 + 256 * i) = xb[i] * rb * nw4[i]; }
    }
}

__global__ void __launch_bounds__(512, 2) fwd_megakernel(Params p) {
    extern __shared__ __attribute__((aligned(16))) unsigned char shm[];
    lds_t lds = (lds_t)shm;
    cg::grid_group grid = cg::this_grid();
    const int G = gridDim.x, bid = blockIdx.x;
    volatile LAS unsigned* xst = (volatile LAS unsigned*)(lds + LDS_BYTES - 16);
    if (threadIdx.x == 0) { xst[0] = 0u; xst[1] = 0u; }
    __syncthreads();
    (void)xcd_barrier_post((unsigned*)(p.ws + OFF_BAR), xst);
    phase0(p, lds);
    grid.sync();
    for (int l = 0; l < 4; ++l) {
        const int kind = lkind(l);
        const int nqk = kind == 1 ? 1024 : 2048;
        for (int rep = 0; rep < REP_P1F; ++rep) phase_p1(p, lds, l, true);
        xcd_barrier(p, lds);
        {
            if (kind == 0) { for (int it = bid; it < 32; it += G) mlstm_chain(p, lds, it >> 2, it & 3); }
            const PP q = launder(p); const bf16_t* WT = (const bf16_t*)(q.ws + OFF_WT);
            pg8::Gemm g{(const bf16_t*)(q.ws + OFF_RQ), WT, MTOK, nqk, 1024};
            pg8::StaticOrder S; S.init(g.M, g.N, G, bid);
            pg8::EpiBf16 E{(bf16_t*)(q.ws + OFF_RO), nqk};
            for (int rep = 0; rep < REP_GEMM; ++rep) pg8::gemm_phase(lds, g, S, E);
        }
        {
            const PP q = launder(p); const bf16_t* WT = (const bf16_t*)(q.ws + OFF_WT);
            pg8::Gemm g{WT + (size_t)nqk * 1024, (const bf16_t*)(q.ws + OFF_RQ), 2048, MTOK, 1024};
            pg8::StaticOrder S; S.init(g.M, g.N, G, (bid + G - (kind == 1 ? 128 : 64) % G) % G);
            pg8::EpiBf16 E{(bf16_t*)(q.ws + OFF_R0), MTOK};
            for (int rep = 0; rep < REP_GEMM; ++rep) pg8::gemm_phase(lds, g, S, E);
        }
        xcd_barrier(p, lds);
        for (int rep = 0; rep < REP_P3; ++rep) { if (kind == 0) phase_p3<256, 0>(p, lds, l); else if (kind == 1) phase_p3<128, 1>(p, lds, l); else phase_p3<256, 2>(p, lds, l); }
        xcd_barrier(p, lds);
        for (int rep = 0; rep < REP_SCAN; ++rep) { if (rep) xcd_barrier(p, lds); if (kind == 1) phase_scan<128>(p, lds, kind); else phase_scan<256>(p, lds, kind); }
        xcd_barrier(p, lds);
        for (int rep = 0; rep < REP_P1; ++rep) phase_p1(p, lds, l, false);
        xcd_barrier(p, lds);
        {
            const PP q = launder(p); const bf16_t* WT = (const bf16_t*)(q.ws + OFF_WT);
            pg8::Gemm g{(const bf16_t*)(q.ws + OFF_RQ), WT + (size_t)(nqk + 2048) * 1024, MTOK, 2048, 1024};
            pg8::StaticOrder S; S.init(g.M, g.N, G, bid);
            pg8::EpiBf16 E{(bf16_t*)(q.ws + OFF_R0), 2048};
            pg8::gemm_phase(lds, g, S, E);
        }
        xcd_barrier(p, lds);
        phase_p5(p, l);
        xcd_barrier(p, lds);
        {
            const PP q = launder(p);
            pg8::Gemm g{(const bf16_t*)(q.ws + OFF_RO), (const bf16_t*)(q.ws + OFF_WO), MTOK, 1024, 2048};
            pg8::StaticOrder S; S.init(g.M, g.N, G, bid);
            pg8::EpiRes E{q.out, (float*)(q.ws + OFF_HCTX), (const float*)(q.ws + OFF_ADA) + (size_t)l * 9 * 3072, l == 3 ? 1 : 0};
            pg8::gemm_phase(lds, g, S, E);
        }
        xcd_barrier(p, lds);
    }
    for (int rep = 0; rep < REP_SYNC; ++rep) xcd_barrier(p, lds);
    phase_final(p);
}

extern "C" void kernel_launch(void* const* d_in, const int* in_sizes, int n_in, void* d_out, int out_size, void* d_ws, size_t ws_size, hipStream_t stream) {
    static int grid = 0;
    if (grid == 0) {
        if (n_in != 38 || ws_size < WS_END) { fprintf(stderr, "kernel_launch: unexpected n_in %d or ws_size %zu (< %zu)\n", n_in, ws_size, (size_t)WS_END); grid = -1; return; }
        int dev = 0, cus = 0, per_cu = 0;
        hipGetDevice(&dev);
        hipDeviceGetAttribute(&cus, hipDeviceAttributeMultiprocessorCount, dev);
        if (hipFuncSetAttribute((const void*)fwd_megakernel, hipFuncAttributeMaxDynamicSharedMemorySize, LDS_BYTES) != hipSuccess) { fprintf(stderr, "hipFuncSetAttribute failed\n"); grid = -1; return; }
        hipOccupancyMaxActiveBlocksPerMultiprocessor(&per_cu, (const void*)fwd_megakernel, 512, LDS_BYTES);
        if (per_cu < 1) per_cu = 1;
        (void)hipGetLastError();
        grid = cus * per_cu;
        if (grid > 256) grid = 256;
    }
    if (grid < 0) return;
    (void)hipMemsetAsync((unsigned char*)d_ws + OFF_BAR, 0, 16384, stream);
    Params p{};
    for (int i = 0; i < 38; ++i) p.in[i] = (const float*)d_in[i];
    p.out = (float*)d_out; p.ws = (unsigned char*)d_ws;
    void* args[] = {&p};
    hipError_t e = hipLaunchCooperativeKernel((const void*)fwd_megakernel, dim3(grid), dim3(512), args, LDS_BYTES, stream);
    if (e != hipSuccess) fprintf(stderr, "cooperative launch failed: %s (grid %d)\n", hipGetErrorString(e), grid);
}
```

Before: 6.391 ms.

## Drop initial copy, use buffer loads and double-buffered LDS operands in scan

Removes the phase-0 copy of x and ctx into the output and context workspace. Layer 0 now reads the original inputs directly, and its residual epilogue takes the source from the inputs. The scan phase switches global accesses to raw buffer loads and stores, and restructures the MFMA loops to double-buffer LDS operand fragments behind sched barriers. It also adds an optional gate-fused epilogue with row stats (off by default) and profiling repeat knobs. The aim is to cut a full-tensor copy and hide LDS latency in the scan, at the cost of more register pressure and more complex code.

Result: no change. 6.291 ms (-1.6%).

```diff
diff --git a/kernel.hip b/kernel.hip
--- a/kernel.hip
+++ b/kernel.hip
@@ -56,6 +56,15 @@
 #ifndef REP_SYNC
 #define REP_SYNC 0
 #endif
+#ifndef REP_P5D
+#define REP_P5D 0
+#endif
+#ifndef REP_OUTD
+#define REP_OUTD 0
+#endif
+#ifndef REP_P0
+#define REP_P0 1
+#endif
 #ifndef REP_P1F
 #define REP_P1F 1
 #endif
@@ -85,9 +94,10 @@
 #pragma unroll
     for (int o = 32; o >= 1; o >>= 1) v += shx(v, o, lane);
     return v; }
-DI float* hrow(const PP& p, int row) {
+DI const float* hrow(const PP& p, int row, int l) {
     const int b = row / LTOK, t = row - b * LTOK;
-    return t < 256 ? (float*)(p.ws + OFF_HCTX) + (size_t)(b * 256 + t) * 1024 : p.out + (size_t)(b * 4096 + t - 256) * 1024;
+    if (l == 0) return t < 256 ? tin(p, 2) + (size_t)(b * 256 + t) * 1024 : tin(p, 0) + (size_t)(b * 4096 + t - 256) * 1024;
+    return t < 256 ? (const float*)(p.ws + OFF_HCTX) + (size_t)(b * 256 + t) * 1024 : p.out + (size_t)(b * 4096 + t - 256) * 1024;
 }
 
 #define XB_TMO      128
@@ -283,14 +293,16 @@
                     *(u32x4*)(rowp + bj * HALF) = w; } }
     }
 };
+struct EpiNull { static constexpr bool PERM = false; float* sink;
+    DI void operator()(const f32x4 (&acc)[2][2][4][2], const Unit& u, int wr, int wc, int fr, int fq) const { if (acc[0][0][0][0][0] == 12345.678f) sink[0] = 1.f; } };
 struct EpiRes {
     static constexpr bool PERM = false;
-    float* out; float* hctx; const float* ada_l; int last;
+    float* out; float* hctx; const float* ada_l; int last; const float* xin; const float* cin;
     DI void operator()(const f32x4 (&acc)[2][2][4][2], const Unit& u, int wr, int wc, int fr, int fq) const {
         const int b = u.pm / 17, tt = u.pm % 17;
-        float* base; const float* g;
-        if (tt == 0) { if (last) return; base = hctx + (size_t)b * 256 * 1024; g = ada_l + 8 * 3072 + 2048; }
-        else { base = out + ((size_t)b * 4096 + (size_t)(tt - 1) * 256) * 1024; g = ada_l + b * 3072 + 2048; }
+        float* base; const float* src; const float* g;
+        if (tt == 0) { if (last) return; base = hctx + (size_t)b * 256 * 1024; src = cin ? cin + (size_t)b * 256 * 1024 : base; g = ada_l + 8 * 3072 + 2048; }
+        else { const size_t o_ = ((size_t)b * 4096 + (size_t)(tt - 1) * 256) * 1024; base = out + o_; src = xin ? xin + o_ : base; g = ada_l + b * 3072 + 2048; }
         const int col0 = u.pn * BM + wc * 32 + 4 * fq;
         f32x4 gv[2][2];
 #pragma unroll
@@ -300,11 +312,11 @@
 #pragma unroll
         for (int ai = 0; ai < 2; ++ai)
 #pragma unroll
-            for (int m = 0; m < 4; ++m) { float* rowp = base + (size_t)(wr * 64 + fr + ai * HALF + m * 16) * 1024 + col0;
+            for (int m = 0; m < 4; ++m) { const size_t ro_ = (size_t)(wr * 64 + fr + ai * HALF + m * 16) * 1024 + col0;
 #pragma unroll
                 for (int bj = 0; bj < 2; ++bj)
 #pragma unroll
-                    for (int n = 0; n < 2; ++n) { f32x4* q = (f32x4*)(rowp + bj * HALF + n * 16); *q = *q + gv[bj][n] * acc[ai][bj][m][n]; } }
+                    for (int n = 0; n < 2; ++n) { const f32x4 hv = *(const f32x4*)(src + ro_ + bj * HALF + n * 16); *(f32x4*)(base + ro_ + bj * HALF + n * 16) = hv + gv[bj][n] * acc[ai][bj][m][n]; } }
     }
 };
 struct EpiGate {
@@ -313,38 +325,39 @@
     DI void operator()(const f32x4 (&acc)[2][2][4][2], const Unit& u, int wr, int wc, int fr, int fq) const {
         const int row0 = u.pm * BM + wr * 64 + fr, col0 = u.pn * BM + wc * 32 + 8 * fq;
         const int b = u.pm / 17, tt = u.pm % 17;
-#pragma unroll
-        for (int ai = 0; ai < 2; ++ai)
-#pragma unroll
-            for (int m = 0; m < 4; ++m) { const int row = row0 + ai * HALF + m * 16;
-#pragma unroll
-                for (int bj = 0; bj < 2; ++bj) { const int col = col0 + bj * HALF;
-                    bf16_t* op = O + (size_t)row * 2048 + col;
-                    const u32x4 ov = *(const u32x4*)op;
-                    float o[8] = {lo_f(ov.x), hi_f(ov.x), lo_f(ov.y), hi_f(ov.y), lo_f(ov.z), hi_f(ov.z), lo_f(ov.w), hi_f(ov.w)};
+        f32x4 hwv[2][2];
+#pragma unroll
+        for (int bj = 0; bj < 2; ++bj) { hwv[bj][0] = *(const f32x4*)(hw + col0 + bj * HALF); hwv[bj][1] = *(const f32x4*)(hw + col0 + bj * HALF + 4); }
+#pragma unroll
+        for (int ai = 0; ai < 2; ++ai) {
+            u32x4 ov[4][2]; f32x2 st[4][2];
+#pragma unroll
+            for (int m = 0; m < 4; ++m)
+#pragma unroll
+                for (int bj = 0; bj < 2; ++bj) { const int row = row0 + ai * HALF + m * 16, col = col0 + bj * HALF;
+                    ov[m][bj] = *(const u32x4*)(O + (size_t)row * 2048 + col); st[m][bj] = stats[(size_t)row * 4 + (col >> 9)]; }
+#pragma unroll
+            for (int m = 0; m < 4; ++m)
+#pragma unroll
+                for (int bj = 0; bj < 2; ++bj) { const int row = row0 + ai * HALF + m * 16, col = col0 + bj * HALF;
+                    const u32x4 v = ov[m][bj];
+                    float o[8] = {lo_f(v.x), hi_f(v.x), lo_f(v.y), hi_f(v.y), lo_f(v.z), hi_f(v.z), lo_f(v.w), hi_f(v.w)};
                     if (tt == 0) { const u32x4 cv = *(const u32x4*)(OCB + (size_t)(b * 256 + (row - u.pm * BM)) * 2048 + col);
                         o[0] += lo_f(cv.x); o[1] += hi_f(cv.x); o[2] += lo_f(cv.y); o[3] += hi_f(cv.y); o[4] += lo_f(cv.z); o[5] += hi_f(cv.z); o[6] += lo_f(cv.w); o[7] += hi_f(cv.w); }
-                    const f32x2 st = stats[(size_t)row * 4 + (col >> 9)];
-                    const f32x4 w0 = *(const f32x4*)(hw + col), w1 = *(const f32x4*)(hw + col + 4);
+                    const float mean = st[m][bj].x, rstd = st[m][bj].y;
                     const f32x4 z0 = acc[ai][bj][m][0], z1 = acc[ai][bj][m][1];
                     float y[8];
 #pragma unroll
-                    for (int e = 0; e < 4; ++e) { y[e] = (o[e] - st.x) * st.y * w0[e] * siluf(z0[e]); y[4 + e] = (o[4 + e] - st.x) * st.y * w1[e] * siluf(z1[e]); }
+                    for (int e = 0; e < 4; ++e) { y[e] = (o[e] - mean) * rstd * hwv[bj][0][e] * siluf(z0[e]); y[4 + e] = (o[4 + e] - mean) * rstd * hwv[bj][1][e] * siluf(z1[e]); }
                     u32x4 w; w.x = pack2(y[0], y[1]); w.y = pack2(y[2], y[3]); w.z = pack2(y[4], y[5]); w.w = pack2(y[6], y[7]);
-                    *(u32x4*)op = w; } }
+                    *(u32x4*)(O + (size_t)row * 2048 + col) = w; }
+        }
     }
 };
 }
 
 DI void phase0(const Params& p, lds_t lds) {
     const int tid = otid(), bid = obid(), G = gridDim.x;
-    { const f32x4* x4 = (const f32x4*)p.in[0]; f32x4* o4 = (f32x4*)p.out; const size_t n = (size_t)8 * 4096 * 1024 / 4;
-      const size_t st_ = (size_t)G * 512;
-      for (size_t i = (size_t)bid * 512 + tid; i < n; i += 4 * st_) {
-          const size_t i1 = i + st_ < n ? i + st_ : i, i2 = i + 2 * st_ < n ? i + 2 * st_ : i, i3 = i + 3 * st_ < n ? i + 3 * st_ : i;
-          const f32x4 a0 = x4[i], a1 = x4[i1], a2 = x4[i2], a3 = x4[i3]; o4[i] = a0; o4[i1] = a1; o4[i2] = a2; o4[i3] = a3; }
-      const f32x4* c4 = (const f32x4*)p.in[2]; f32x4* h4 = (f32x4*)(p.ws + OFF_HCTX); const size_t m = (size_t)8 * 256 * 1024 / 4;
-      for (size_t i = (size_t)bid * 512 + tid; i < m; i += (size_t)G * 512) h4[i] = c4[i]; }
     if (tid == 0) {
 #pragma unroll
         for (int i = 0; i < 38; ++i) ((const float**)(p.ws + OFF_TAB))[i] = p.in[i]; }
@@ -412,6 +425,31 @@
             x[i] = x[i] * rstd * nw4[i] * (scl + 1.f) + sh;
             u32x2 w; w.x = pack2(x[i][0], x[i][1]); w.y = pack2(x[i][2], x[i][3]);
             *(u32x2*)(U + (size_t)row * 1024 + lane * 4 + 256 * i) = w; }
+        if (STATS) {
+            const bf16_t* Og = (const bf16_t*)(p.ws + OFF_RO); const bf16_t* OCB = (const bf16_t*)(p.ws + OFF_OCB); f32x2* stg = (f32x2*)(p.ws + OFF_STATS);
+            u32x4 ov[4];
+#pragma unroll
+            for (int hh = 0; hh < 4; ++hh) ov[hh] = *(const u32x4*)(Og + (size_t)row * 2048 + hh * 512 + lane * 8);
+            f32x2 mine = {0.f, 1.f};
+#pragma unroll
+            for (int hh = 0; hh < 4; ++hh) {
+                const int col = hh * 512 + lane * 8;
+                float o[8] = {lo_f(ov[hh].x), hi_f(ov[hh].x), lo_f(ov[hh].y), hi_f(ov[hh].y), lo_f(ov[hh].z), hi_f(ov[hh].z), lo_f(ov[hh].w), hi_f(ov[hh].w)};
+                if (t < 256) { const u32x4 cv = *(const u32x4*)(OCB + (size_t)(b * 256 + t) * 2048 + col);
+                    o[0] += lo_f(cv.x); o[1] += hi_f(cv.x); o[2] += lo_f(cv.y); o[3] += hi_f(cv.y); o[4] += lo_f(cv.z); o[5] += hi_f(cv.z); o[6] += lo_f(cv.w); o[7] += hi_f(cv.w); }
+                float mean = 0.f;
+                if (STATS == 1) { float sm = 0.f;
+#pragma unroll
+                    for (int e = 0; e < 8; ++e) sm += o[e];
+                    mean = wsum(sm, lane) * (1.f / 512.f); }
+                float qq = 0.f;
+#pragma unroll
+                for (int e = 0; e < 8; ++e) { const float dlt = o[e] - mean; qq += dlt * dlt; }
+                const float rs_ = rsqrtf(wsum(qq, lane) * (1.f / 512.f) + 1e-6f);
+                if (lane == hh) mine = (f32x2){mean, rs_};
+            }
+            if (lane < 4) stg[(size_t)row * 4 + lane] = mine;
+        }
         if (NG > 0) {
             float v[NG > 0 ? NG : 1];
 #pragma unroll
@@ -433,7 +471,7 @@
     const int stride = gridDim.x * 8;
     for (int rowa = blockIdx.x * 8 + wid; rowa < MTOK; rowa += 2 * stride) {
         const int rowb = rowa + stride; const bool hb = rowb < MTOK;
-        const float* hpa = hrow(p, rowa); const float* hpb = hrow(p, hb ? rowb : rowa);
+        const float* hpa = hrow(p, rowa, l); const float* hpb = hrow(p, hb ? rowb : rowa, l);
         f32x4 xa[4], xb[4];
 #pragma unroll
         for (int i = 0; i < 4; ++i) { xa[i] = *(const f32x4*)(hpa + lane * 4 + 256 * i); xb[i] = *(const f32x4*)(hpb + lane * 4 + 256 * i); }
@@ -460,7 +498,12 @@
         else if (kind == 1) p1_rows<32, 0>(p, lds, l, U, inw, ldin, 5120, nullptr);
         else p1_rows<0, 0>(p, lds, l, U, inw, ldin, 0, nullptr);
     } else {
+#ifdef FUSE_GATE
+        if (kind == 1) p1_rows<0, 2>(p, lds, l, (bf16_t*)(p.ws + OFF_RQ), inw, ldin, 0, nullptr);
+        else p1_rows<0, 1>(p, lds, l, (bf16_t*)(p.ws + OFF_RQ), inw, ldin, 0, nullptr);
+#else
         p1_rows<0, 0>(p, lds, l, (bf16_t*)(p.ws + OFF_RQ), inw, ldin, 0, nullptr);
+#endif
     }
 }
 
@@ -713,20 +756,25 @@
 #pragma unroll
     for (int i = 0; i < DK / 64; ++i) prq[i] = 1.f;
     const int l8 = tid & 7;
+    const unsigned voffO = (unsigned)(fr * 2048 + 16 * wid + 4 * fq) * 2u;
+    const unsigned voffF = (unsigned)tid * 4u, voffR = (unsigned)(tid / (DK / 8)) * 4u;
     const unsigned voffQ = (unsigned)((tid / (DK / 8)) * ldq + (tid % (DK / 8)) * 8) * 2u, voffT = (unsigned)tid * 16u, voffV = (unsigned)((tid >> 3) * MTOK + l8 * 8) * 2u;
+    const __amdgpu_buffer_rsrc_t rs_ws = __builtin_amdgcn_make_buffer_rsrc((void*)p.ws, (short)0, (int)WS_END, 0x00020000);
+    const unsigned qdir_ = (unsigned)OFF_RQ + (kind == 1 ? (unsigned)dir * (unsigned)(MTOK * 512 * 2) : 0u);
 #define SCAN_ISSUE(sn) do { \
-        const int c_ = chunk_of(dir, (sn)), row0_ = b * LTOK + c_ * 64; const size_t sidx_ = (size_t)dbh * LTOK + c_ * 64; \
-        const char* qb_ = (const char*)(Qg + (size_t)row0_ * ldq + h * DK); \
-        _Pragma("unroll") for (int i = 0; i < DK / 64; ++i) pq[i] = *(const u32x4*)(qb_ + (size_t)i * (4096 / DK) * ldq * 2 + voffQ); \
-        const char* kb_ = (const char*)(KTg + (size_t)((kind == 1 ? dbh : (b * 4 + h)) * 68 + c_) * (DK * 64)); \
-        _Pragma("unroll") for (int i = 0; i < DK / 64; ++i) pk[i] = *(const u32x4*)(kb_ + i * 8192 + voffT); \
-        if (kind != 1 && tid < 64) pks = SK[sidx_ + tid]; \
-        const char* vb_ = (const char*)(VT + (size_t)(h * 512 + vs * 128) * MTOK + row0_); \
-        _Pragma("unroll") for (int i = 0; i < 2; ++i) pv[i] = *(const u32x4*)(vb_ + (size_t)i * 64 * MTOK * 2 + voffV); \
-        ps = *(const u32x4*)((const char*)(Sg + (size_t)(dbh * 68 + c_) * 4096) + voffT); \
-        if (kind != 1) { _Pragma("unroll") for (int i = 0; i < DK / 64; ++i) prq[i] = SR[sidx_ + (tid + 512 * i) / (DK / 8)]; } \
-        if (kind == 0 && tid < 64) { prs = RSUM[sidx_ + tid]; pfl = SF[sidx_ + tid]; } \
-        if (kind == 1 && tid < 128) pdec = DEC[(size_t)(dbh * 68 + c_) * 128 + tid]; \
+        const int c_ = chunk_of(dir, (sn)), row0_ = b * LTOK + c_ * 64; const unsigned sidx4_ = (unsigned)(dbh * LTOK + c_ * 64) * 4u; \
+        const unsigned qs_ = qdir_ + (unsigned)(row0_ * ldq + h * DK) * 2u; \
+        _Pragma("unroll") for (int i = 0; i < DK / 64; ++i) pq[i] = __builtin_amdgcn_raw_buffer_load_b128(rs_ws, voffQ, qs_ + (unsigned)(i * (4096 / DK) * ldq * 2), 0); \
+        const unsigned ks_ = (unsigned)OFF_RK + (unsigned)(((kind == 1 ? dbh : (b * 4 + h)) * 68 + c_) * (DK * 64)) * 2u; \
+        _Pragma("unroll") for (int i = 0; i < DK / 64; ++i) pk[i] = __builtin_amdgcn_raw_buffer_load_b128(rs_ws, voffT, ks_ + (unsigned)(i * 8192), 0); \
+        if (kind != 1 && tid < 64) pks = __builtin_bit_cast(float, __builtin_amdgcn_raw_buffer_load_b32(rs_ws, voffF, (unsigned)OFF_SK + sidx4_, 0)); \
+        const unsigned vs_ = (unsigned)OFF_R0 + (unsigned)((h * 512 + vs * 128) * MTOK + row0_) * 2u; \
+        _Pragma("unroll") for (int i = 0; i < 2; ++i) pv[i] = __builtin_amdgcn_raw_buffer_load_b128(rs_ws, voffV, vs_ + (unsigned)(i * 64 * MTOK * 2), 0); \
+        ps = __builtin_amdgcn_raw_buffer_load_b128(rs_ws, voffT, (unsigned)OFF_RS + (unsigned)((dbh * 68 + c_) * 4096) * 2u, 0); \
+        if (kind != 1) { _Pragma("unroll") for (int i = 0; i < DK / 64; ++i) prq[i] = __builtin_bit_cast(float, __builtin_amdgcn_raw_buffer_load_b32(rs_ws, voffR, (unsigned)OFF_SR + sidx4_ + (unsigned)(i * (4096 / DK) * 4), 0)); } \
+        if (kind == 0 && tid < 64) { prs = __builtin_bit_cast(float, __builtin_amdgcn_raw_buffer_load_b32(rs_ws, voffF, (unsigned)OFF_RSUM + sidx4_, 0)); \
+                                     pfl = __builtin_bit_cast(float, __builtin_amdgcn_raw_buffer_load_b32(rs_ws, voffF, (unsigned)OFF_SF + sidx4_, 0)); } \
+        if (kind == 1 && tid < 128) pdec = __builtin_bit_cast(float, __builtin_amdgcn_raw_buffer_load_b32(rs_ws, voffF, (unsigned)OFF_DEC + (unsigned)((dbh * 68 + c_) * 128) * 4u, 0)); \
         if (kind != 1) pdsc = DECS[dbh * 68 + c_]; \
     } while (0)
     SCAN_ISSUE(s_lo);
@@ -753,7 +801,7 @@
         u32x2 oo[4];
         if (s >= 36) {
 #pragma unroll
-            for (int rb = 0; rb < 4; ++rb) oo[rb] = *(const u32x2*)(Og + (size_t)(row0 + 16 * rb + fr) * 2048 + h * 512 + vs * 128 + 16 * wid + 4 * fq); }
+            for (int rb = 0; rb < 4; ++rb) oo[rb] = __builtin_amdgcn_raw_buffer_load_b64(rs_ws, voffO, (unsigned)OFF_RO + (unsigned)((row0 + 16 * rb) * 2048 + h * 512 + vs * 128) * 2u, 0); }
         if (s + 1 < s_hi) SCAN_ISSUE(s + 1);
         if (kind == 0) {
             { const int j = tid >> 3, part = tid & 7; float a = 0.f;
@@ -771,38 +819,52 @@
                 S.nreg = dsc * S.nreg + sum; nl[(par ^ 1) * 256 + tid] = S.nreg; }
             __syncthreads();
         }
-        bf16x8 bv[2];
-#pragma unroll
-        for (int ks = 0; ks < 2; ++ks) bv[ks] = *(const LAS bf16x8*)(VTl + (16 * wid + fr) * 144 + ks * 64 + fq * 16);
         f32x4 ax[4];
 #pragma unroll
         for (int rb = 0; rb < 4; ++rb) ax[rb] = (f32x4){0.f, 0.f, 0.f, 0.f};
-#pragma unroll
-        for (int kk = 0; kk < DK / 32; ++kk) {
+        u32x4 fa[2][4];
+#define SCAN_LOADQ(slot, kk_) do { _Pragma("unroll") for (int rb = 0; rb < 4; ++rb) { \
+            const u32x2 q0_ = *(const LAS u32x2*)(Ql + (16 * rb + fr) * QSTR + (32 * (kk_) + 4 * fq) * 2); \
+            const u32x2 q1_ = *(const LAS u32x2*)(Ql + (16 * rb + fr) * QSTR + (32 * (kk_) + 16 + 4 * fq) * 2); \
+            fa[slot][rb] = (u32x4){q0_.x, q0_.y, q1_.x, q1_.y}; } } while (0)
+#define SCAN_LOADS(slot, ks_) do { _Pragma("unroll") for (int rb = 0; rb < 4; ++rb) \
+            fa[slot][rb] = *(const LAS u32x4*)(Sl + (16 * rb + fr) * 144 + (ks_) * 64 + fq * 16); } while (0)
+#define SCAN_LOADK(slot, tp_) do { _Pragma("unroll") for (int q_ = 0; q_ < 4; ++q_) \
+            fa[slot][q_] = *(const LAS u32x4*)(KTl + (16 * (2 * (tp_) + (q_ >> 1)) + fr) * 144 + (q_ & 1) * 64 + fq * 16); } while (0)
+        constexpr int NKK = DK / 32;
+        SCAN_LOADQ(0, 0);
+#pragma unroll
+        for (int kk = 0; kk < NKK; ++kk) {
+            if (kk + 1 < NKK) SCAN_LOADQ((kk + 1) & 1, kk + 1); else SCAN_LOADS((kk + 1) & 1, 0);
+            __builtin_amdgcn_sched_barrier(0);
             u32x4 sw; sw.x = pack2(S.st[2 * kk][0], S.st[2 * kk][1]); sw.y = pack2(S.st[2 * kk][2], S.st[2 * kk][3]);
             sw.z = pack2(S.st[2 * kk + 1][0], S.st[2 * kk + 1][1]); sw.w = pack2(S.st[2 * kk + 1][2], S.st[2 * kk + 1][3]);
             const bf16x8 sf = __builtin_bit_cast(bf16x8, sw);
 #pragma unroll
-            for (int rb = 0; rb < 4; ++rb) {
-                const u32x2 q0 = *(const LAS u32x2*)(Ql + (16 * rb + fr) * QSTR + (32 * kk + 4 * fq) * 2);
-                const u32x2 q1 = *(const LAS u32x2*)(Ql + (16 * rb + fr) * QSTR + (32 * kk + 16 + 4 * fq) * 2);
-                u32x4 qw; qw.x = q0.x; qw.y = q0.y; qw.z = q1.x; qw.w = q1.y;
-                ax[rb] = MFMA16(sf, __builtin_bit_cast(bf16x8, qw), ax[rb]);
-            }
-        }
-#pragma unroll
-        for (int ks = 0; ks < 2; ++ks)
-#pragma unroll
-            for (int rb = 0; rb < 4; ++rb) { const bf16x8 sa = *(const LAS bf16x8*)(Sl + (16 * rb + fr) * 144 + ks * 64 + fq * 16); ax[rb] = MFMA16(bv[ks], sa, ax[rb]); }
+            for (int rb = 0; rb < 4; ++rb) ax[rb] = MFMA16(sf, __builtin_bit_cast(bf16x8, fa[kk & 1][rb]), ax[rb]);
+            __builtin_amdgcn_sched_barrier(0);
+        }
+        bf16x8 bv[2];
+#pragma unroll
+        for (int ks = 0; ks < 2; ++ks) bv[ks] = *(const LAS bf16x8*)(VTl + (16 * wid + fr) * 144 + ks * 64 + fq * 16);
+        SCAN_LOADS((NKK + 1) & 1, 1);
+        __builtin_amdgcn_sched_barrier(0);
+#pragma unroll
+        for (int rb = 0; rb < 4; ++rb) ax[rb] = MFMA16(bv[0], __builtin_bit_cast(bf16x8, fa[NKK & 1][rb]), ax[rb]);
+        __builtin_amdgcn_sched_barrier(0);
+        SCAN_LOADK(NKK & 1, 0);
+        __builtin_amdgcn_sched_barrier(0);
+#pragma unroll
+        for (int rb = 0; rb < 4; ++rb) ax[rb] = MFMA16(bv[1], __builtin_bit_cast(bf16x8, fa[(NKK + 1) & 1][rb]), ax[rb]);
+        __builtin_amdgcn_sched_barrier(0);
         const bool to_cb = (dir == 1) && (s < 4);
 #pragma unroll
         for (int rb = 0; rb < 4; ++rb) { const int j = 16 * rb + fr;
             f32x4 v = ax[rb];
             if (kind == 0) { const float den = rsl[j] + qnl[j]; const float inv = 1.f / fmaxf(fabsf(den), fll[j]); v = v * inv; }
-            bf16_t* dst = to_cb ? OCB + (size_t)(b * 256 + c * 64 + j) * 2048 : Og + (size_t)(row0 + j) * 2048;
-            dst += h * 512 + vs * 128 + 16 * wid + 4 * fq;
+            const unsigned dsto = (to_cb ? (unsigned)OFF_OCB + (unsigned)((b * 256 + c * 64 + 16 * rb) * 2048) * 2u : (unsigned)OFF_RO + (unsigned)((row0 + 16 * rb) * 2048) * 2u) + (unsigned)(h * 512 + vs * 128) * 2u;
             if (s >= 36) { const u32x2 o = oo[rb]; v[0] += lo_f(o.x); v[1] += hi_f(o.x); v[2] += lo_f(o.y); v[3] += hi_f(o.y); }
-            u32x2 w; w.x = pack2(v[0], v[1]); w.y = pack2(v[2], v[3]); *(u32x2*)dst = w; }
+            u32x2 w; w.x = pack2(v[0], v[1]); w.y = pack2(v[2], v[3]); __builtin_amdgcn_raw_buffer_store_b64(w, rs_ws, voffO, dsto, 0); }
         bf16x8 bvs[2];
 #pragma unroll
         for (int ks = 0; ks < 2; ++ks) {
@@ -813,15 +875,26 @@
                 bvs[ks] = __builtin_bit_cast(bf16x8, w); }
             else bvs[ks] = bv[ks];
         }
-#pragma unroll
-        for (int t = 0; t < NT; ++t) {
-            f32x4 d4 = {dsc, dsc, dsc, dsc};
-            if (kind == 1) d4 = *(const LAS f32x4*)(decl + 16 * t + 4 * fq);
-            f32x4 stv = S.st[t] * d4;
-#pragma unroll
-            for (int ks = 0; ks < 2; ++ks) { const bf16x8 ka = *(const LAS bf16x8*)(KTl + (16 * t + fr) * 144 + ks * 64 + fq * 16); stv = MFMA16(ka, bvs[ks], stv); }
-            S.st[t] = stv;
-        }
+        __builtin_amdgcn_sched_barrier(0);
+        constexpr int NTP = NT / 2;
+#pragma unroll
+        for (int tp = 0; tp < NTP; ++tp) {
+            const int cur = (NKK + tp) & 1;
+            if (tp + 1 < NTP) SCAN_LOADK(cur ^ 1, tp + 1);
+            __builtin_amdgcn_sched_barrier(0);
+#pragma unroll
+            for (int u = 0; u < 2; ++u) { const int t = 2 * tp + u;
+                f32x4 d4 = {dsc, dsc, dsc, dsc};
+                if (kind == 1) d4 = *(const LAS f32x4*)(decl + 16 * t + 4 * fq);
+                f32x4 stv = S.st[t] * d4;
+                stv = MFMA16(__builtin_bit_cast(bf16x8, fa[cur][2 * u]), bvs[0], stv);
+                stv = MFMA16(__builtin_bit_cast(bf16x8, fa[cur][2 * u + 1]), bvs[1], stv);
+                S.st[t] = stv; }
+            __builtin_amdgcn_sched_barrier(0);
+        }
+#undef SCAN_LOADQ
+#undef SCAN_LOADS
+#undef SCAN_LOADK
         __syncthreads();
     }
 }
@@ -846,12 +919,13 @@
     }
 }
 
-DI void phase_p5(const Params& pin, int l) {
+DI void phase_p5(const Params& pin, int l, bool dummy) {
     const PP p = launder(pin);
     const int kind = lkind(l), lb = lbase(l);
     const int tid = otid(), wid = tid >> 6, lane = tid & 63;
     const float* hw = tin(p, lb + (kind == 0 ? 7 : (kind == 1 ? 6 : 5)));
     bf16_t* Og = (bf16_t*)(p.ws + OFF_RO); const bf16_t* Z = (const bf16_t*)(p.ws + OFF_R0); const bf16_t* OCB = (const bf16_t*)(p.ws + OFF_OCB);
+    bf16_t* Yg = dummy ? (bf16_t*)(p.ws + OFF_RQ) : Og;
     const bool center = kind != 1;
     auto proc = [&](int row, const u32x4 (&ovv)[4], const u32x4 (&zvv)[4]) {
         const int b = row / LTOK, t = row - b * LTOK;
@@ -878,7 +952,7 @@
 #pragma unroll
             for (int e = 0; e < 8; ++e) y[e] = o[e] * rstd * (e < 4 ? w0[e] : w1[e - 4]) * siluf(z[e]);
             u32x4 w; w.x = pack2(y[0], y[1]); w.y = pack2(y[2], y[3]); w.z = pack2(y[4], y[5]); w.w = pack2(y[6], y[7]);
-            *(u32x4*)(Og + (size_t)row * 2048 + col) = w;
+            *(u32x4*)(Yg + (size_t)row * 2048 + col) = w;
         }
     };
     const int stride = gridDim.x * 8;
@@ -926,7 +1000,7 @@
     if (threadIdx.x == 0) { xst[0] = 0u; xst[1] = 0u; }
     __syncthreads();
     (void)xcd_barrier_post((unsigned*)(p.ws + OFF_BAR), xst);
-    phase0(p, lds);
+    for (int rep = 0; rep < REP_P0; ++rep) phase0(p, lds);
     grid.sync();
     for (int l = 0; l < 4; ++l) {
         const int kind = lkind(l);
@@ -959,17 +1033,26 @@
             const PP q = launder(p); const bf16_t* WT = (const bf16_t*)(q.ws + OFF_WT);
             pg8::Gemm g{(const bf16_t*)(q.ws + OFF_RQ), WT + (size_t)(nqk + 2048) * 1024, MTOK, 2048, 1024};
             pg8::StaticOrder S; S.init(g.M, g.N, G, bid);
+#ifdef FUSE_GATE
+            pg8::EpiGate E{(bf16_t*)(q.ws + OFF_RO), (const bf16_t*)(q.ws + OFF_OCB), (const f32x2*)(q.ws + OFF_STATS), tin(q, lbase(l) + (kind == 0 ? 7 : (kind == 1 ? 6 : 5)))};
+            pg8::gemm_phase(lds, g, S, E);
+        }
+        xcd_barrier(p, lds);
+#else
             pg8::EpiBf16 E{(bf16_t*)(q.ws + OFF_R0), 2048};
             pg8::gemm_phase(lds, g, S, E);
         }
         xcd_barrier(p, lds);
-        phase_p5(p, l);
+        for (int rep = 0; rep < REP_P5D; ++rep) phase_p5(p, l, true);
+        phase_p5(p, l, false);
         xcd_barrier(p, lds);
+#endif
         {
             const PP q = launder(p);
             pg8::Gemm g{(const bf16_t*)(q.ws + OFF_RO), (const bf16_t*)(q.ws + OFF_WO), MTOK, 1024, 2048};
             pg8::StaticOrder S; S.init(g.M, g.N, G, bid);
-            pg8::EpiRes E{q.out, (float*)(q.ws + OFF_HCTX), (const float*)(q.ws + OFF_ADA) + (size_t)l * 9 * 3072, l == 3 ? 1 : 0};
+            { pg8::EpiNull E0{(float*)(q.ws + OFF_STATS)}; for (int rep = 0; rep < REP_OUTD; ++rep) pg8::gemm_phase(lds, g, S, E0); }
+            pg8::EpiRes E{q.out, (float*)(q.ws + OFF_HCTX), (const float*)(q.ws + OFF_ADA) + (size_t)l * 9 * 3072, l == 3 ? 1 : 0, l == 0 ? tin(q, 0) : nullptr, l == 0 ? tin(q, 2) : nullptr};
             pg8::gemm_phase(lds, g, S, E);
         }
         xcd_barrier(p, lds);
```
